# Kernel tuning notes

Measured on AMD Instinct MI355X. Metric: run time of the kernel, lower is better.

Reference implementation:

```python
"""One inference step of a 4-layer hybrid decoder trunk (YOCO-style dual path).

Layers 0..N_A-1: pre-RMSNorm gated DeltaNet (short causal conv on q/k/v, per-head
data-dependent decay, delta rule) + pre-RMSNorm SwiGLU FFN.
One shared K/V is projected from RMSNorm of the residual stream after the last
A layer (including its FFN). Layers N_A..DEPTH-1: pre-RMSNorm sliding-window GQA
(window 128, learned per-head sinks, shared T5 relative-position bias) reading
that shared K/V with their own query projections + SwiGLU FFN. Final RMSNorm.

Inputs:
  x_prompt    (BATCH, SEQ, D_MODEL)        new sequences, positions 0..SEQ-1
  x_sample    (DEC_BATCH, DEC_SEQ, D_MODEL) new tokens at PAST_LEN..PAST_LEN+DEC_SEQ-1
  state_delta (N_A_LAYERS, DEC_BATCH, DN_V_HEADS, DN_HEAD_DIM, DN_HEAD_DIM) delta-rule states
  state_conv  (N_A_LAYERS, DEC_BATCH, DN_CONV_W-1, DN_CONV_DIM) last pre-conv q/k/v rows
  cache_k_win (DEC_BATCH, WINDOW, SWA_KV_HEADS, SWA_HEAD_DIM) shared keys of last WINDOW positions
  cache_v_win (DEC_BATCH, WINDOW, SWA_KV_HEADS, SWA_HEAD_DIM) shared values of last WINDOW positions
  + weights.
Returns the tuple:
  (y_prompt (BATCH, SEQ, D_MODEL), y_sample (DEC_BATCH, DEC_SEQ, D_MODEL),
   state_delta_prompt (N_A_LAYERS, BATCH, DN_V_HEADS, DN_HEAD_DIM, DN_HEAD_DIM),
   state_conv_prompt (N_A_LAYERS, BATCH, DN_CONV_W-1, DN_CONV_DIM),
   cache_k_win_prompt (BATCH, WINDOW, SWA_KV_HEADS, SWA_HEAD_DIM),
   cache_v_win_prompt (BATCH, WINDOW, SWA_KV_HEADS, SWA_HEAD_DIM),
   state_delta_sample, state_conv_sample, cache_k_win_sample, cache_v_win_sample)
  with the sample entries shaped like the corresponding inputs (leading dim DEC_BATCH).
"""
import math
import jax, jax.numpy as jnp
from jax import lax

D_MODEL = 2048
BATCH = 4
SEQ = 2048
DEPTH = 4
DEC_BATCH = 32
DEC_SEQ = 1

N_A_LAYERS = DEPTH // 2
N_B_LAYERS = DEPTH - N_A_LAYERS
DN_HEAD_DIM = 128
DN_QK_HEADS = D_MODEL // 128
DN_V_HEADS = 2 * DN_QK_HEADS
DN_KEY_DIM = DN_QK_HEADS * DN_HEAD_DIM
DN_VAL_DIM = DN_V_HEADS * DN_HEAD_DIM
DN_CONV_DIM = 2 * DN_KEY_DIM + DN_VAL_DIM
DN_CONV_W = 4
DN_CHUNK = 64
DN_IN_DIM = DN_CONV_DIM + DN_VAL_DIM + 2 * DN_V_HEADS
SWA_HEAD_DIM = 64
SWA_HEADS = D_MODEL // SWA_HEAD_DIM
SWA_KV_HEADS = SWA_HEADS // 8
SWA_GROUP = SWA_HEADS // SWA_KV_HEADS
SWA_Q_DIM = SWA_HEADS * SWA_HEAD_DIM
SWA_KV_DIM = SWA_KV_HEADS * SWA_HEAD_DIM
WINDOW = 128
ATTN_SCALE = SWA_HEAD_DIM ** -0.5
REL_BUCKETS = 32
REL_MAX_DIST = 128
D_FF = -(-8 * D_MODEL // (3 * 256)) * 256
EPS = 1e-6


def rms_norm(x, g):
    x32 = x.astype(jnp.float32)
    y = x32 * lax.rsqrt(jnp.mean(x32 * x32, axis=-1, keepdims=True) + EPS)
    return (y * g.astype(jnp.float32)).astype(x.dtype)


def l2_normalize(x):
    x32 = x.astype(jnp.float32)
    return x32 * lax.rsqrt(jnp.sum(x32 * x32, axis=-1, keepdims=True) + EPS)


def swiglu_ffn(h, w_gate_up, w_down):
    gate, up = jnp.split(h @ w_gate_up, 2, axis=-1)
    return (jax.nn.silu(gate) * up) @ w_down


def gated_delta_chunked(q, k, v, g, beta):
    '''Exact chunked (WY) form of the per-token gated delta rule, zero initial state.
    q,k,v: (B,L,H,d) f32; g (log decay), beta: (B,L,H). Returns o (B,L,H,dv), S (B,H,dk,dv).'''
    B, L, H, dk = q.shape
    dv = v.shape[-1]
    C = DN_CHUNK
    N = L // C
    def to_chunks(t):
        return jnp.moveaxis(t.reshape((B, N, C, H) + t.shape[3:]), 3, 1)
    q, k, v, g, beta = (to_chunks(t) for t in (q, k, v, g, beta))
    gc = jnp.cumsum(g, axis=-1)
    idx = jnp.arange(C)
    incl = idx[:, None] >= idx[None, :]
    strict = idx[:, None] > idx[None, :]
    diff = gc[..., :, None] - gc[..., None, :]
    decay = jnp.where(incl, jnp.exp(jnp.where(incl, diff, 0.0)), 0.0)
    kb = k * beta[..., None]
    a_mat = jnp.where(strict, jnp.einsum('bhnid,bhnjd->bhnij', kb, k) * decay, 0.0)
    eye = jnp.eye(C, dtype=jnp.float32)
    t_mat = lax.linalg.triangular_solve(a_mat + eye, jnp.broadcast_to(eye, a_mat.shape),
                                        left_side=True, lower=True)
    u = t_mat @ (v * beta[..., None])
    w = t_mat @ (kb * jnp.exp(gc)[..., None])
    intra = jnp.einsum('bhnid,bhnjd->bhnij', q, k) * decay
    g_last = gc[..., -1]
    q_dec = q * jnp.exp(gc)[..., None]
    k_dec = k * jnp.exp(g_last[..., None] - gc)[..., None]

    def chunk_step(S, xs):
        u_n, w_n, q_n, intra_n, k_n, gl_n = xs
        v_new = u_n - w_n @ S
        o_n = q_n @ S + intra_n @ v_new
        S = S * jnp.exp(gl_n)[..., None, None] + jnp.einsum('bhcd,bhce->bhde', k_n, v_new)
        return S, o_n

    xs = tuple(jnp.moveaxis(t, 2, 0) for t in (u, w, q_dec, intra, k_dec, g_last))
    S0 = jnp.zeros((B, H, dk, dv), jnp.float32)
    S, o = lax.scan(chunk_step, S0, xs)
    o = jnp.moveaxis(o, 0, 2).reshape(B, H, L, dv).transpose(0, 2, 1, 3)
    return o, S


def gated_delta_recurrent(q, k, v, g, beta, S0):
    '''Per-token gated delta rule from carried state S0 (B,H,dk,dv).'''
    def token_step(S, xs):
        q_t, k_t, v_t, g_t, b_t = xs
        S = S * jnp.exp(g_t)[..., None, None]
        kv_mem = jnp.einsum('bhde,bhd->bhe', S, k_t)
        S = S + jnp.einsum('bhd,bhe->bhde', k_t, (v_t - kv_mem) * b_t[..., None])
        return S, jnp.einsum('bhde,bhd->bhe', S, q_t)
    xs = tuple(jnp.moveaxis(t, 1, 0) for t in (q, k, v, g, beta))
    S, o = lax.scan(token_step, S0, xs)
    return jnp.moveaxis(o, 0, 1), S


def deltanet_mixer(h, conv_prev, S0, w_in, conv_w, a_log, dt_bias, gnorm, w_out):
    '''h: normed input (B,L,D). conv_prev/S0 None for new sequences.'''
    B, L, _ = h.shape
    proj = h @ w_in
    o1 = DN_CONV_DIM
    o2 = o1 + DN_VAL_DIM
    o3 = o2 + DN_V_HEADS
    qkv_raw, z, b_raw, a_raw = proj[..., :o1], proj[..., o1:o2], proj[..., o2:o3], proj[..., o3:]
    if conv_prev is None:
        prev = jnp.zeros((B, DN_CONV_W - 1, DN_CONV_DIM), qkv_raw.dtype)
    else:
        prev = conv_prev.astype(qkv_raw.dtype)
    x_ext = jnp.concatenate([prev, qkv_raw], axis=1)
    conv = x_ext[:, 0:L] * conv_w[0]
    for j in range(1, DN_CONV_W):
        conv = conv + x_ext[:, j:j + L] * conv_w[j]
    qkv = jax.nn.silu(conv)
    rep = DN_V_HEADS // DN_QK_HEADS
    q = qkv[..., :DN_KEY_DIM].reshape(B, L, DN_QK_HEADS, DN_HEAD_DIM)
    k = qkv[..., DN_KEY_DIM:2 * DN_KEY_DIM].reshape(B, L, DN_QK_HEADS, DN_HEAD_DIM)
    v = qkv[..., 2 * DN_KEY_DIM:].reshape(B, L, DN_V_HEADS, DN_HEAD_DIM).astype(jnp.float32)
    q = jnp.repeat(l2_normalize(q) * DN_HEAD_DIM ** -0.5, rep, axis=2)
    k = jnp.repeat(l2_normalize(k), rep, axis=2)
    beta = jax.nn.sigmoid(b_raw.astype(jnp.float32))
    g = -jnp.exp(a_log.astype(jnp.float32)) * jax.nn.softplus(a_raw.astype(jnp.float32) + dt_bias.astype(jnp.float32))
    if S0 is None:
        o, S = gated_delta_chunked(q, k, v, g, beta)
    else:
        o, S = gated_delta_recurrent(q, k, v, g, beta, S0.astype(jnp.float32))
    z = z.reshape(B, L, DN_V_HEADS, DN_HEAD_DIM).astype(jnp.float32)
    o = rms_norm(o, gnorm) * jax.nn.silu(z)
    y = o.astype(h.dtype).reshape(B, L, DN_VAL_DIM) @ w_out
    return y, x_ext[:, -(DN_CONV_W - 1):], S


def t5_bucket(dist):
    '''Causal T5 bucketing of distance q_pos - k_pos >= 0 into REL_BUCKETS buckets.'''
    d = jnp.maximum(dist, 0)
    max_exact = REL_BUCKETS // 2
    large = max_exact + (jnp.log(jnp.maximum(d, max_exact).astype(jnp.float32) / max_exact)
                         / math.log(REL_MAX_DIST / max_exact)
                         * (REL_BUCKETS - max_exact)).astype(jnp.int32)
    return jnp.where(d < max_exact, d, jnp.minimum(large, REL_BUCKETS - 1))


def sink_attention(q, k, v, dist, valid, rel_bias, sinks):
    '''q (...,Tq,KV,G,hd), k/v (...,Tk,KV,hd), dist (Tq,Tk), valid broadcastable to scores.'''
    s = jnp.einsum('...qkgd,...ckd->...kgqc', q, k, preferred_element_type=jnp.float32) * ATTN_SCALE
    bias = jnp.moveaxis(rel_bias[t5_bucket(dist)], -1, 0).reshape((SWA_KV_HEADS, SWA_GROUP) + dist.shape)
    s = jnp.where(valid, s + bias.astype(jnp.float32), -jnp.inf)
    sink = sinks.astype(jnp.float32).reshape(SWA_KV_HEADS, SWA_GROUP)[:, :, None, None]
    m = jnp.maximum(jnp.max(s, axis=-1, keepdims=True), sink)
    p = jnp.exp(s - m)
    p = p / (jnp.sum(p, axis=-1, keepdims=True) + jnp.exp(sink - m))
    return jnp.einsum('...kgqc,...ckd->...qkgd', p.astype(v.dtype), v)


def swa_prompt(q, k, v, rel_bias, sinks):
    '''Banded blocks: query block n reads key blocks n-1 and n. q (B,L,KV,G,hd), k/v (B,L,KV,hd).'''
    B, L = q.shape[:2]
    nb = L // WINDOW
    qb = q.reshape(B, nb, WINDOW, SWA_KV_HEADS, SWA_GROUP, SWA_HEAD_DIM)
    pad = ((0, 0), (WINDOW, 0), (0, 0), (0, 0))
    kp = jnp.pad(k, pad).reshape(B, nb + 1, WINDOW, SWA_KV_HEADS, SWA_HEAD_DIM)
    vp = jnp.pad(v, pad).reshape(B, nb + 1, WINDOW, SWA_KV_HEADS, SWA_HEAD_DIM)
    kb = jnp.concatenate([kp[:, :-1], kp[:, 1:]], axis=2)
    vb = jnp.concatenate([vp[:, :-1], vp[:, 1:]], axis=2)
    qi = jnp.arange(WINDOW)[:, None]
    ci = jnp.arange(2 * WINDOW)[None, :]
    dist = qi + WINDOW - ci
    key_pos = jnp.arange(nb)[:, None, None] * WINDOW - WINDOW + ci
    valid = (dist >= 0) & (dist < WINDOW) & (key_pos >= 0)
    o = sink_attention(qb, kb, vb, dist, valid[:, None, None], rel_bias, sinks)
    return o.reshape(B, L, SWA_Q_DIM)


def swa_sample(q, k_all, v_all, rel_bias, sinks):
    '''q (B,T,KV,G,hd); k_all/v_all (B,WINDOW+T,KV,hd) = window buffer followed by new rows.'''
    B, T = q.shape[:2]
    Tk = k_all.shape[1]
    qi = jnp.arange(T)[:, None]
    ci = jnp.arange(Tk)[None, :]
    dist = qi + (Tk - T) - ci
    valid = (dist >= 0) & (dist < WINDOW)
    o = sink_attention(q, k_all, v_all, dist, valid, rel_bias, sinks)
    return o.reshape(B, T, SWA_Q_DIM)


def trunk(x, prompt, state_delta, state_conv, cache_k_win, cache_v_win,
          norm_mix, norm_ffn, w_in_a, conv_w_a, a_log, dt_bias, gnorm_a, w_out_a,
          norm_kv, w_kv, w_q_b, w_o_b, sinks, rel_bias, w_gate_up, w_down, norm_final):
    B, L, _ = x.shape
    new_delta, new_conv = [], []
    for i in range(N_A_LAYERS):
        h = rms_norm(x, norm_mix[i])
        y, conv_buf, S = deltanet_mixer(h, None if prompt else state_conv[i],
                                        None if prompt else state_delta[i],
                                        w_in_a[i], conv_w_a[i], a_log[i], dt_bias[i],
                                        gnorm_a[i], w_out_a[i])
        x = x + y
        x = x + swiglu_ffn(rms_norm(x, norm_ffn[i]), w_gate_up[i], w_down[i])
        new_delta.append(S)
        new_conv.append(conv_buf)
    kv = rms_norm(x, norm_kv) @ w_kv
    k_new = kv[..., :SWA_KV_DIM].reshape(B, L, SWA_KV_HEADS, SWA_HEAD_DIM)
    v_new = kv[..., SWA_KV_DIM:].reshape(B, L, SWA_KV_HEADS, SWA_HEAD_DIM)
    if prompt:
        k_all, v_all = k_new, v_new
    else:
        k_all = jnp.concatenate([cache_k_win.astype(k_new.dtype), k_new], axis=1)
        v_all = jnp.concatenate([cache_v_win.astype(v_new.dtype), v_new], axis=1)
    for j in range(N_B_LAYERS):
        i = N_A_LAYERS + j
        h = rms_norm(x, norm_mix[i])
        q = (h @ w_q_b[j]).reshape(B, L, SWA_KV_HEADS, SWA_GROUP, SWA_HEAD_DIM)
        if prompt:
            o = swa_prompt(q, k_all, v_all, rel_bias, sinks[j])
        else:
            o = swa_sample(q, k_all, v_all, rel_bias, sinks[j])
        x = x + o @ w_o_b[j]
        x = x + swiglu_ffn(rms_norm(x, norm_ffn[i]), w_gate_up[i], w_down[i])
    y = rms_norm(x, norm_final)
    return y, jnp.stack(new_delta), jnp.stack(new_conv), k_all[:, -WINDOW:], v_all[:, -WINDOW:]


def setup_inputs(seed: int = 0) -> dict:
    key = jax.random.key(seed)
    ks = jax.random.split(key, 24)
    def nrm(k, shape, scale):
        return jax.random.normal(k, shape, jnp.float32) * scale
    D = D_MODEL
    dt = jnp.exp(jax.random.uniform(ks[11], (N_A_LAYERS, DN_V_HEADS), jnp.float32,
                                    minval=math.log(1e-3), maxval=math.log(1e-1)))
    return {
        'x_prompt': nrm(ks[0], (BATCH, SEQ, D), 1.0),
        'x_sample': nrm(ks[1], (DEC_BATCH, DEC_SEQ, D), 1.0),
        'state_delta': nrm(ks[2], (N_A_LAYERS, DEC_BATCH, DN_V_HEADS, DN_HEAD_DIM, DN_HEAD_DIM), 0.05),
        'state_conv': nrm(ks[3], (N_A_LAYERS, DEC_BATCH, DN_CONV_W - 1, DN_CONV_DIM), 1.0),
        'cache_k_win': nrm(ks[4], (DEC_BATCH, WINDOW, SWA_KV_HEADS, SWA_HEAD_DIM), 1.0),
        'cache_v_win': nrm(ks[5], (DEC_BATCH, WINDOW, SWA_KV_HEADS, SWA_HEAD_DIM), 1.0),
        'norm_mix': 1.0 + nrm(ks[6], (DEPTH, D), 0.05),
        'norm_ffn': 1.0 + nrm(ks[7], (DEPTH, D), 0.05),
        'w_in_a': nrm(ks[8], (N_A_LAYERS, D, DN_IN_DIM), D ** -0.5),
        'conv_w_a': nrm(ks[9], (N_A_LAYERS, DN_CONV_W, DN_CONV_DIM), DN_CONV_W ** -0.5),
        'a_log': jnp.log(jax.random.uniform(ks[10], (N_A_LAYERS, DN_V_HEADS), jnp.float32, minval=1.0, maxval=16.0)),
        'dt_bias': dt + jnp.log(-jnp.expm1(-dt)),
        'gnorm_a': 1.0 + nrm(ks[12], (N_A_LAYERS, DN_HEAD_DIM), 0.05),
        'w_out_a': nrm(ks[13], (N_A_LAYERS, DN_VAL_DIM, D), DN_VAL_DIM ** -0.5),
        'norm_kv': 1.0 + nrm(ks[14], (D,), 0.05),
        'w_kv': nrm(ks[15], (D, 2 * SWA_KV_DIM), D ** -0.5),
        'w_q_b': nrm(ks[16], (N_B_LAYERS, D, SWA_Q_DIM), D ** -0.5),
        'w_o_b': nrm(ks[17], (N_B_LAYERS, SWA_Q_DIM, D), SWA_Q_DIM ** -0.5),
        'sinks': nrm(ks[18], (N_B_LAYERS, SWA_HEADS), 0.5),
        'rel_bias': nrm(ks[19], (REL_BUCKETS, SWA_HEADS), 0.5),
        'w_gate_up': nrm(ks[20], (DEPTH, D, 2 * D_FF), D ** -0.5),
        'w_down': nrm(ks[21], (DEPTH, D_FF, D), D_FF ** -0.5),
        'norm_final': 1.0 + nrm(ks[22], (D,), 0.05),
    }


def reference(x_prompt, x_sample, state_delta, state_conv, cache_k_win, cache_v_win,
              norm_mix, norm_ffn, w_in_a, conv_w_a, a_log, dt_bias, gnorm_a, w_out_a,
              norm_kv, w_kv, w_q_b, w_o_b, sinks, rel_bias, w_gate_up, w_down, norm_final):
    y_prompt, delta_p, conv_p, k_win_p, v_win_p = trunk(
        x_prompt, True, None, None, None, None,
        norm_mix, norm_ffn, w_in_a, conv_w_a, a_log, dt_bias, gnorm_a, w_out_a,
        norm_kv, w_kv, w_q_b, w_o_b, sinks, rel_bias, w_gate_up, w_down, norm_final)
    y_sample, delta_s, conv_s, k_win_s, v_win_s = trunk(
        x_sample, False, state_delta, state_conv, cache_k_win, cache_v_win,
        norm_mix, norm_ffn, w_in_a, conv_w_a, a_log, dt_bias, gnorm_a, w_out_a,
        norm_kv, w_kv, w_q_b, w_o_b, sinks, rel_bias, w_gate_up, w_down, norm_final)
    return (y_prompt, y_sample, delta_p, conv_p, k_win_p, v_win_p, delta_s, conv_s, k_win_s, v_win_s)
```

## Files before the change

### kernel.hip

```cpp
#include <hip/hip_runtime.h>
#include <cstdio>
#include <cstdint>
#include <cmath>
namespace pg8 {
#define PG8_LAS __attribute__((address_space(3)))
typedef unsigned short bf16_t;
typedef short bf16x8 __attribute__((ext_vector_type(8)));
typedef float f32x4 __attribute__((ext_vector_type(4)));
typedef unsigned u32x4 __attribute__((ext_vector_type(4)));
constexpr int BM = 256, BK = 64, HALF = 128, HTB = HALF * BK * 2  , STAGE_BYTES = 8 * HTB, NXCD = 8, WGM = 8;

__host__ __device__ __forceinline__ int lds_byte(int r, int c) { const int st = (r >> 4) * 2 + (c >> 5), rr = r & 15, cc = c & 31, ob = rr * 64 + cc * 2; return st * 1024 + (ob ^ (((ob >> 9) & 1) << 5)); }
__host__ __device__ __forceinline__ void stage_rc(int b, int& R, int& C) { const int st = b / 1024, sb = b % 1024, swz = sb ^ (((sb >> 9) & 1) << 5); R = (st >> 1) * 16 + swz / 64; C = (st & 1) * 32 + (swz % 64) / 2; }
__host__ __device__ __forceinline__ int perm32(int rho) { const int n = rho >> 4, i = rho & 15; return 8 * (i >> 2) + 4 * n + (i & 3); }

struct Unit { int pm, pn; };
struct Gemm { const bf16_t* A; const bf16_t* Bt; int M, N, K; };

struct StaticOrder {
    int nM, nN, nwg, G, c;
    __host__ __device__ void init(int M, int N, int G_, int c_) { nM = M / BM; nN = N / BM; nwg = nM * nN; G = G_; c = c_; }
    __host__ __device__ bool next(int i, Unit& u) const {
        const long L = (long)i * G + c; if (L >= nwg) return false;
        int wgid = (int)L; { const int q = nwg / NXCD, r = nwg % NXCD, xcd = wgid % NXCD, off = wgid / NXCD; wgid = (xcd < r ? xcd * (q + 1) : r * (q + 1) + (xcd - r) * q) + off; }
        const int nig = WGM * nN, gid = wgid / nig, fm = gid * WGM, gsz = (nM - fm) < WGM ? (nM - fm) : WGM;
        u.pm = fm + ((wgid % nig) % gsz); u.pn = (wgid % nig) / gsz; return true;
    }
    __device__ __forceinline__ void a_ready(const Unit&) const {}
    __device__ __forceinline__ void done(const Unit&) const {}
};

__device__ __forceinline__ unsigned cvt_pk_bf16(float lo, float hi) { unsigned r; asm volatile("v_cvt_pk_bf16_f32 %0, %1, %2" : "=v"(r) : "v"(lo), "v"(hi)); return r; }
typedef float f32x2 __attribute__((ext_vector_type(2)));
template <class Epi, class Sched, bool ALIGN_EPI = false, bool SP2 = false>
__device__ __forceinline__ void gemm_phase(PG8_LAS unsigned char* lds, const Gemm g, const Sched& S, const Epi& E) {
    int tid = threadIdx.x; asm volatile("" : "+v"(tid));
    const int wid = __builtin_amdgcn_readfirstlane(tid >> 6), lane = tid & 63, wr = wid >> 2, wc = wid & 3, fr = lane & 15, fq = lane >> 4;
    const int K = g.K, nt = K / BK;
    unsigned voffA[2], voffB[2];
#pragma unroll
    for (int i = 0; i < 2; ++i) { int R, C; stage_rc(tid * 16 + i * 8192, R, C); const int Rb = Epi::PERM ? ((R & ~31) + perm32(R & 31)) : R;
        voffA[i] = (unsigned)(R * K + C) * 2u; voffB[i] = (unsigned)(Rb * K + C) * 2u; }
    const size_t kstep = (size_t)(BK * 2);
    const size_t hstep = (size_t)HALF * K * 2;
    const size_t tstep = 2 * hstep;
    const unsigned ldsw = (unsigned)wid * 1024u;
    const int aoff = lds_byte(wr * 64 + fr, fq * 8), boff = lds_byte(wc * 32 + fr, fq * 8);
#define PG8_SA(b, h) (((b) * 2 + (h)) * HTB)
#define PG8_SB(b, h) ((4 + (b) * 2 + (h)) * HTB)
#define PG8_STAGE(bufoff, gbase, voff) do { _Pragma("unroll") for (int _i = 0; _i < 2; ++_i) \
        __builtin_amdgcn_global_load_lds((const unsigned*)((const char*)(gbase) + (voff)[_i]), (PG8_LAS unsigned*)(lds + (bufoff) + ldsw + _i * 8192), 16, 0, 0); } while (0)
#define PG8_LDA(dst, b, h) do { _Pragma("unroll") for (int m = 0; m < 4; ++m) _Pragma("unroll") for (int k = 0; k < 2; ++k) dst[m][k] = *(const PG8_LAS bf16x8*)(lds + PG8_SA(b, h) + aoff + m * 2048 + k * 1024); } while (0)
#define PG8_LDB(dst, b, h) do { _Pragma("unroll") for (int n = 0; n < 2; ++n) _Pragma("unroll") for (int k = 0; k < 2; ++k) dst[n][k] = *(const PG8_LAS bf16x8*)(lds + PG8_SB(b, h) + boff + n * 2048 + k * 1024); } while (0)
#define PG8_MMA(ai, bj, At, Bt) do { __builtin_amdgcn_s_setprio(1); _Pragma("unroll") for (int m = 0; m < 4; ++m) _Pragma("unroll") for (int n = 0; n < 2; ++n) _Pragma("unroll") for (int k = 0; k < 2; ++k) \
        acc[ai][bj][m][n] = __builtin_amdgcn_mfma_f32_16x16x32_bf16(Bt[n][k], At[m][k], acc[ai][bj][m][n], 0, 0, 0); __builtin_amdgcn_s_setprio(0); } while (0)
#define PG8_WAIT_V(n) asm volatile("s_waitcnt vmcnt(" #n ")" ::: "memory")
#define PG8_WAIT_L(n) asm volatile("s_waitcnt lgkmcnt(" #n ")" ::: "memory")
#define PG8_BAR __builtin_amdgcn_s_barrier()
#define PG8_SCHED __builtin_amdgcn_sched_barrier(0)
    Unit cur, nxt; int ui = 0;
    if (!S.next(0, cur)) return;
    f32x4 acc[2][2][4][2];
#pragma unroll
    for (int a = 0; a < 2; ++a)
#pragma unroll
        for (int b = 0; b < 2; ++b)
#pragma unroll
            for (int m = 0; m < 4; ++m)
#pragma unroll
                for (int n = 0; n < 2; ++n) acc[a][b][m][n] = (f32x4){0.f, 0.f, 0.f, 0.f};
    bf16x8 At[4][2], B0[2][2], B1[2][2];
    const char* cA = (const char*)g.A + (size_t)cur.pm * tstep; const char* cB = (const char*)g.Bt + (size_t)cur.pn * tstep;
    S.a_ready(cur);
    if constexpr (SP2) {
        PG8_STAGE(PG8_SB(0, 0), cB, voffB); PG8_STAGE(PG8_SB(0, 1), cB + hstep, voffB); PG8_STAGE(PG8_SA(0, 0), cA, voffA); PG8_STAGE(PG8_SA(0, 1), cA + hstep, voffA);
        if (wr == 1) PG8_BAR;
        PG8_WAIT_V(2); PG8_BAR;
        PG8_STAGE(PG8_SB(1, 0), cB + kstep, voffB); PG8_STAGE(PG8_SA(1, 0), cA + kstep, voffA); PG8_STAGE(PG8_SB(1, 1), cB + hstep + kstep, voffB);
        PG8_WAIT_V(6); PG8_BAR;
    } else {
        PG8_STAGE(PG8_SB(0, 0), cB, voffB); PG8_STAGE(PG8_SA(0, 0), cA, voffA); PG8_STAGE(PG8_SB(0, 1), cB + hstep, voffB); PG8_STAGE(PG8_SA(0, 1), cA + hstep, voffA);
        if (wr == 1) PG8_BAR;
        PG8_WAIT_V(4); PG8_BAR;
        PG8_STAGE(PG8_SB(1, 0), cB + kstep, voffB); PG8_STAGE(PG8_SA(1, 0), cA + kstep, voffA); PG8_STAGE(PG8_SB(1, 1), cB + hstep + kstep, voffB);
        PG8_WAIT_V(6); PG8_BAR;
    }
    for (;;) {
        const bool has_next = S.next(ui + 1, nxt);
        const char* nA = has_next ? (const char*)g.A + (size_t)nxt.pm * tstep : cA; const char* nB = has_next ? (const char*)g.Bt + (size_t)nxt.pn * tstep : cB;
        for (int t = 0; t < nt; t += 2) {
            const bool last = (t == nt - 2);
            const char* a1 = cA + (size_t)(t + 1) * kstep;
            const char* a2 = last ? nA : cA + (size_t)(t + 2) * kstep; const char* b2 = last ? nB : cB + (size_t)(t + 2) * kstep;
            const char* a3 = a2 + kstep; const char* b3 = b2 + kstep;
            if (last && has_next) S.a_ready(nxt);
            if constexpr (SP2) {
            PG8_LDB(B0, 0, 0); PG8_LDB(B1, 0, 1); PG8_SCHED; PG8_LDA(At, 0, 0); PG8_STAGE(PG8_SA(1, 1), a1 + hstep, voffA);
            PG8_WAIT_V(8); PG8_WAIT_L(0); PG8_BAR; PG8_MMA(0, 0, At, B0); PG8_MMA(0, 1, At, B1); PG8_BAR; PG8_SCHED;
            PG8_LDA(At, 0, 1); PG8_STAGE(PG8_SB(0, 0), b2, voffB); PG8_STAGE(PG8_SB(0, 1), b2 + hstep, voffB); PG8_STAGE(PG8_SA(0, 0), a2, voffA);
            PG8_WAIT_V(8); PG8_WAIT_L(0); PG8_BAR; PG8_MMA(1, 0, At, B0); PG8_MMA(1, 1, At, B1); PG8_BAR; PG8_SCHED;
            PG8_LDB(B0, 1, 0); PG8_LDB(B1, 1, 1); PG8_SCHED; PG8_LDA(At, 1, 0); PG8_STAGE(PG8_SA(0, 1), a2 + hstep, voffA);
            PG8_WAIT_V(8); PG8_WAIT_L(0); PG8_BAR; PG8_MMA(0, 0, At, B0); PG8_MMA(0, 1, At, B1); PG8_BAR; PG8_SCHED;
            PG8_LDA(At, 1, 1); PG8_STAGE(PG8_SB(1, 0), b3, voffB); PG8_STAGE(PG8_SB(1, 1), b3 + hstep, voffB); PG8_STAGE(PG8_SA(1, 0), a3, voffA);
            PG8_WAIT_V(8); PG8_WAIT_L(0); PG8_BAR; PG8_MMA(1, 0, At, B0); PG8_MMA(1, 1, At, B1); PG8_BAR; PG8_SCHED;
            } else {
            PG8_LDB(B0, 0, 0); PG8_SCHED; PG8_LDA(At, 0, 0); PG8_STAGE(PG8_SA(1, 1), a1 + hstep, voffA);
            PG8_WAIT_L(8); PG8_BAR; PG8_WAIT_L(0); PG8_MMA(0, 0, At, B0); PG8_BAR; PG8_SCHED;
            PG8_LDB(B1, 0, 1); PG8_STAGE(PG8_SB(0, 0), b2, voffB);
            PG8_BAR; PG8_WAIT_L(0); PG8_MMA(0, 1, At, B1); PG8_BAR;
            PG8_LDA(At, 0, 1); PG8_STAGE(PG8_SA(0, 0), a2, voffA);
            PG8_BAR; PG8_WAIT_L(0); PG8_MMA(1, 0, At, B0); PG8_BAR; PG8_SCHED;
            PG8_STAGE(PG8_SB(0, 1), b2 + hstep, voffB);
            PG8_WAIT_V(6); PG8_BAR; PG8_MMA(1, 1, At, B1); PG8_BAR;
            PG8_LDB(B0, 1, 0); PG8_SCHED; PG8_LDA(At, 1, 0); PG8_STAGE(PG8_SA(0, 1), a2 + hstep, voffA);
            PG8_WAIT_L(8); PG8_BAR; PG8_WAIT_L(0); PG8_MMA(0, 0, At, B0); PG8_BAR; PG8_SCHED;
            PG8_LDB(B1, 1, 1); PG8_STAGE(PG8_SB(1, 0), b3, voffB);
            PG8_BAR; PG8_WAIT_L(0); PG8_MMA(0, 1, At, B1); PG8_BAR;
            PG8_LDA(At, 1, 1); PG8_STAGE(PG8_SA(1, 0), a3, voffA);
            PG8_BAR; PG8_WAIT_L(0); PG8_MMA(1, 0, At, B0); PG8_BAR; PG8_SCHED;
            PG8_STAGE(PG8_SB(1, 1), b3 + hstep, voffB);
            PG8_WAIT_V(6); PG8_BAR; PG8_MMA(1, 1, At, B1); PG8_BAR;
            }
        }
        if constexpr (ALIGN_EPI) { if (wr == 0) PG8_BAR; }
        if constexpr (!Epi::AFTER_DRAIN) { E(acc, cur, wr, wc, fr, fq); S.done(cur); }
        if (!has_next) break;
#pragma unroll
        for (int a = 0; a < 2; ++a)
#pragma unroll
            for (int b = 0; b < 2; ++b)
#pragma unroll
                for (int m = 0; m < 4; ++m)
#pragma unroll
                    for (int n = 0; n < 2; ++n) acc[a][b][m][n] = (f32x4){0.f, 0.f, 0.f, 0.f};
        cur = nxt; cA = nA; cB = nB; ++ui;
        if constexpr (ALIGN_EPI) { if (wr == 1) PG8_BAR; }
    }
    PG8_WAIT_V(0);
    if constexpr (!ALIGN_EPI) { if (wr == 0) PG8_BAR; }
    PG8_BAR;
    if constexpr (Epi::AFTER_DRAIN) { E.fused(acc, cur, wr, wc, fr, fq, lds, wid, lane); S.done(cur); }
#undef PG8_SA
#undef PG8_SB
#undef PG8_STAGE
#undef PG8_LDA
#undef PG8_LDB
#undef PG8_MMA
#undef PG8_WAIT_V
#undef PG8_WAIT_L
#undef PG8_BAR
#undef PG8_SCHED
}
}

constexpr int D = 2048, BATCH = 4, SEQ = 2048, MP = BATCH * SEQ, SB = 32;
constexpr int INW = 12288, INDIM = 12352, CONVD = 8192, VALD = 4096, FF = 5632, GU = 2 * FF;
constexpr int NCH = 32;
constexpr float EPS = 1e-6f;
constexpr float LOG2E = 1.4426950408889634f;
constexpr float QSCALE = 0.125f * LOG2E;
constexpr int NWAVES = 8, NTHR = 512;

constexpr size_t MiB = 1u << 20;
constexpr size_t WS_CTL = 0, CTL_ZERO_BYTES = 4 * MiB;
constexpr size_t WS_WIN = 4 * MiB;
constexpr size_t WS_WBA = 100 * MiB;
constexpr size_t WS_WOUT = 101 * MiB;
constexpr size_t WS_WGU = 133 * MiB;
constexpr size_t WS_WDN = 309 * MiB;
constexpr size_t WS_WQKV = 397 * MiB;
constexpr size_t WS_WQ1 = 407 * MiB;
constexpr size_t WS_WO = 415 * MiB;
constexpr size_t WS_X = 431 * MiB;
constexpr size_t WS_XB = 495 * MiB;
constexpr size_t WS_PROJ = 527 * MiB;
constexpr size_t WS_BETA = 719 * MiB;
constexpr size_t WS_G = 720 * MiB;
constexpr size_t WS_PREPA = 721 * MiB;
constexpr size_t WS_PREPU = 945 * MiB;
constexpr size_t WS_EGL = 1009 * MiB;
constexpr size_t WS_OG = 1010 * MiB;
constexpr size_t WS_MID = 1074 * MiB;
constexpr size_t WS_Q = 1162 * MiB;
constexpr size_t WS_K = 1194 * MiB;
constexpr size_t WS_VT = 1198 * MiB;
constexpr size_t WS_AO = 1202 * MiB;
constexpr size_t WS_SMP = 1234 * MiB;
constexpr size_t WS_SSQP = 1242 * MiB;
constexpr size_t WS_SSQSP = 1251 * MiB;
constexpr size_t WS_END = 1252 * MiB;
constexpr size_t SM_XS = 0;
constexpr size_t SM_XSB = 262144;
constexpr size_t SM_PROJS = 393216;
constexpr size_t SM_QKVS = 2 * MiB;
constexpr size_t SM_BETAS = 3 * MiB;
constexpr size_t SM_GS = 3 * MiB + 4096;
constexpr size_t SM_OGS = 3 * MiB + 8192;
constexpr size_t SM_MIDS = 4 * MiB;
constexpr size_t SM_QS = 5 * MiB;
constexpr size_t SM_KVS = 5 * MiB + 262144;
constexpr size_t SM_AOS = 6 * MiB;
constexpr int CW_BAR = 4096;
constexpr int CW_SSQ = 16384;
constexpr int CW_SSQS = 16384 + 9 * 8192;
constexpr int PREPA_REC = 57344, PREPU_REC = 16384;

constexpr int LDS_BYTES = 147456, MISC_OFF = LDS_BYTES - 256;

#define GAS __attribute__((address_space(1)))
#define LAS __attribute__((address_space(3)))
typedef unsigned short bf16_t;
typedef unsigned u32x4 __attribute__((ext_vector_type(4)));
typedef unsigned u32x2 __attribute__((ext_vector_type(2)));
typedef float f32x4 __attribute__((ext_vector_type(4)));
typedef float f32x16 __attribute__((ext_vector_type(16)));
typedef short bf16x8 __attribute__((ext_vector_type(8)));
typedef short bf16x4 __attribute__((ext_vector_type(4)));
#define LDS_WAIT() asm volatile("s_waitcnt lgkmcnt(0)" ::: "memory")
#define VM_WAIT() asm volatile("s_waitcnt vmcnt(0)" ::: "memory")
#define MFMA16(a, b, c) __builtin_amdgcn_mfma_f32_16x16x32_bf16((a), (b), (c), 0, 0, 0)
#define MFMA32(a, b, c) __builtin_amdgcn_mfma_f32_32x32x16_bf16((a), (b), (c), 0, 0, 0)

__device__ __forceinline__ float bf2f(bf16_t v) { return __uint_as_float((unsigned)v << 16); }
typedef float f32x2_t __attribute__((ext_vector_type(2))); typedef __bf16 bf16x2_t __attribute__((ext_vector_type(2)));
__device__ __forceinline__ unsigned pk2(float lo, float hi) { const f32x2_t v = {lo, hi}; const bf16x2_t b = __builtin_convertvector(v, bf16x2_t); return __builtin_bit_cast(unsigned, b); }
__device__ __forceinline__ bf16_t f2bf(float f) { return (bf16_t)(pk2(f, 0.f) & 0xffffu); }
__device__ __forceinline__ float fast_exp2(float x) { return __builtin_amdgcn_exp2f(x); }
__device__ __forceinline__ float fast_exp(float x) { return __builtin_amdgcn_exp2f(x * LOG2E); }
__device__ __forceinline__ float fast_rcp(float x) { return __builtin_amdgcn_rcpf(x); }
__device__ __forceinline__ float silu_f(float x) { return x * fast_rcp(1.0f + fast_exp(-x)); }
__device__ __forceinline__ float rinv_of(float ssq) { return 1.0f / sqrtf(ssq * (1.0f / D) + EPS); }
__device__ __forceinline__ float wave_sum(float v) {
#pragma unroll
    for (int o = 1; o < 64; o <<= 1) v += __shfl_xor(v, o);
    return v;
}
__device__ __forceinline__ float rinv_row4(const float* ssqp, int row, int fq) {
    const f32x4* p = (const f32x4*)(ssqp + (size_t)row * 32 + 8 * fq); const f32x4 a = p[0], b = p[1];
    float s = ((a[0] + a[1]) + (a[2] + a[3])) + ((b[0] + b[1]) + (b[2] + b[3]));
    s += __shfl_xor(s, 16); s += __shfl_xor(s, 32);
    return rinv_of(s);
}
__device__ __forceinline__ float rinv_row_full(const float* ssqp, int row) {
    const f32x4* p = (const f32x4*)(ssqp + (size_t)row * 32); float s = 0.f;
#pragma unroll
    for (int i = 0; i < 8; ++i) { const f32x4 a = p[i]; s += (a[0] + a[1]) + (a[2] + a[3]); }
    return rinv_of(s);
}
__device__ __forceinline__ int crow32(int r, int hi) { return (r & 3) + 8 * (r >> 2) + 4 * hi; }

namespace pg8 {
struct EpiProj {
    static constexpr bool PERM = true, AFTER_DRAIN = false;
    bf16_t* O; int ldc; const float* ssq; int silu_from;
    __device__ __forceinline__ void operator()(const f32x4 (&acc)[2][2][4][2], const Unit& u, int wr, int wc, int fr, int fq) const {
        asm volatile("" : "+v"(fr), "+v"(fq));
        const int row0 = u.pm * BM + wr * 64 + fr, col0 = u.pn * BM + wc * 32 + 8 * fq;
#pragma unroll
        for (int ai = 0; ai < 2; ++ai)
#pragma unroll
            for (int m = 0; m < 4; ++m) { const int row = row0 + ai * HALF + m * 16; const float ri = rinv_row4(ssq, row, fq); bf16_t* rowp = O + (size_t)row * ldc + col0;
#pragma unroll
                for (int bj = 0; bj < 2; ++bj) { f32x4 v0 = acc[ai][bj][m][0] * ri, v1 = acc[ai][bj][m][1] * ri;
                    if (u.pn >= silu_from) {
#pragma unroll
                        for (int e = 0; e < 4; ++e) { v0[e] = silu_f(v0[e]); v1[e] = silu_f(v1[e]); } }
                    u32x4 w; w.x = cvt_pk_bf16(v0[0], v0[1]); w.y = cvt_pk_bf16(v0[2], v0[3]); w.z = cvt_pk_bf16(v1[0], v1[1]); w.w = cvt_pk_bf16(v1[2], v1[3]);
                    *(u32x4*)(rowp + bj * HALF) = w; } }
    }
};
struct EpiRes {
    static constexpr bool PERM = true, AFTER_DRAIN = false;
    const float* base; float* X; bf16_t* XB; float* ssq;
    __device__ __forceinline__ void operator()(const f32x4 (&acc)[2][2][4][2], const Unit& u, int wr, int wc, int fr, int fq) const {
        asm volatile("" : "+v"(fr), "+v"(fq));
        const int row0 = u.pm * BM + wr * 64 + fr, col0 = u.pn * BM + wc * 32 + 8 * fq;
#pragma unroll
        for (int ai = 0; ai < 2; ++ai)
#pragma unroll
            for (int m = 0; m < 4; ++m) { const int row = row0 + ai * HALF + m * 16; const size_t off = (size_t)row * D + col0; float s = 0.f;
#pragma unroll
                for (int bj = 0; bj < 2; ++bj) { const f32x4 b0 = *(const f32x4*)(base + off + bj * HALF), b1 = *(const f32x4*)(base + off + bj * HALF + 4);
                    const f32x4 v0 = acc[ai][bj][m][0] + b0, v1 = acc[ai][bj][m][1] + b1;
                    *(f32x4*)(X + off + bj * HALF) = v0; *(f32x4*)(X + off + bj * HALF + 4) = v1;
                    u32x4 w; w.x = cvt_pk_bf16(v0[0], v0[1]); w.y = cvt_pk_bf16(v0[2], v0[3]); w.z = cvt_pk_bf16(v1[0], v1[1]); w.w = cvt_pk_bf16(v1[2], v1[3]);
                    *(u32x4*)(XB + off + bj * HALF) = w;
                    s += (v0[0] * v0[0] + v0[1] * v0[1]) + (v0[2] * v0[2] + v0[3] * v0[3]) + (v1[0] * v1[0] + v1[1] * v1[1]) + (v1[2] * v1[2] + v1[3] * v1[3]); }
                s += __shfl_xor(s, 16); s += __shfl_xor(s, 32);
                if (fq == 0) ssq[(size_t)row * 32 + u.pn * 4 + wc] = s; }
    }
};
struct EpiSwiglu {
    static constexpr bool PERM = true, AFTER_DRAIN = false;
    bf16_t* O; const float* ssq;
    __device__ __forceinline__ void operator()(const f32x4 (&acc)[2][2][4][2], const Unit& u, int wr, int wc, int fr, int fq) const {
        asm volatile("" : "+v"(fr), "+v"(fq));
        const int row0 = u.pm * BM + wr * 64 + fr, col0 = u.pn * HALF + wc * 32 + 8 * fq;
#pragma unroll
        for (int ai = 0; ai < 2; ++ai)
#pragma unroll
            for (int m = 0; m < 4; ++m) { const int row = row0 + ai * HALF + m * 16; const float ri = rinv_row4(ssq, row, fq); float o[8];
#pragma unroll
                for (int n = 0; n < 2; ++n)
#pragma unroll
                    for (int e = 0; e < 4; ++e) { const float g = acc[ai][0][m][n][e] * ri, up = acc[ai][1][m][n][e] * ri; o[4 * n + e] = silu_f(g) * up; }
                u32x4 w; w.x = cvt_pk_bf16(o[0], o[1]); w.y = cvt_pk_bf16(o[2], o[3]); w.z = cvt_pk_bf16(o[4], o[5]); w.w = cvt_pk_bf16(o[6], o[7]);
                *(u32x4*)(O + (size_t)row * FF + col0) = w; }
    }
};
struct EpiQKV {
    static constexpr bool PERM = true, AFTER_DRAIN = false;
    bf16_t* Q; bf16_t* KB; bf16_t* VT; float* kwin; float* vwin; const float* ssq;
    __device__ __forceinline__ void operator()(const f32x4 (&acc)[2][2][4][2], const Unit& u, int wr, int wc, int fr, int fq) const {
        asm volatile("" : "+v"(fr), "+v"(fq));
        const int row0 = u.pm * BM + wr * 64 + fr, cl0 = wc * 32 + 8 * fq;
#pragma unroll
        for (int ai = 0; ai < 2; ++ai)
#pragma unroll
            for (int m = 0; m < 4; ++m) { const int row = row0 + ai * HALF + m * 16; const float ri = rinv_row4(ssq, row, fq); const int b = row >> 11, t = row & 2047;
#pragma unroll
                for (int bj = 0; bj < 2; ++bj) { const f32x4 v0 = acc[ai][bj][m][0] * ri, v1 = acc[ai][bj][m][1] * ri; const int cl = cl0 + bj * HALF;
                    if (u.pn < 8) {
                        u32x4 w; w.x = cvt_pk_bf16(v0[0], v0[1]); w.y = cvt_pk_bf16(v0[2], v0[3]); w.z = cvt_pk_bf16(v1[0], v1[1]); w.w = cvt_pk_bf16(v1[2], v1[3]);
                        *(u32x4*)(Q + (size_t)row * D + u.pn * BM + cl) = w;
                    } else if (u.pn == 8) {
                        u32x4 w; w.x = cvt_pk_bf16(v0[0], v0[1]); w.y = cvt_pk_bf16(v0[2], v0[3]); w.z = cvt_pk_bf16(v1[0], v1[1]); w.w = cvt_pk_bf16(v1[2], v1[3]);
                        *(u32x4*)(KB + (size_t)row * 256 + cl) = w;
                        if (t >= SEQ - 128) { float* o = kwin + ((size_t)(b * 128 + t - (SEQ - 128))) * 256 + cl; *(f32x4*)o = v0; *(f32x4*)(o + 4) = v1; }
                    } else {
                        const float vv[8] = {v0[0], v0[1], v0[2], v0[3], v1[0], v1[1], v1[2], v1[3]};
#pragma unroll
                        for (int e = 0; e < 8; ++e) { const int c = cl + e; VT[((size_t)(b * 4 + (c >> 6)) * 64 + (c & 63)) * SEQ + t] = (bf16_t)(cvt_pk_bf16(vv[e], 0.f) & 0xffffu); }
                        if (t >= SEQ - 128) { float* o = vwin + ((size_t)(b * 128 + t - (SEQ - 128))) * 256 + cl; *(f32x4*)o = v0; *(f32x4*)(o + 4) = v1; }
                    } } }
    }
};
}

__device__ __forceinline__ void tr_item(const float* __restrict__ src, int ld, int col0, int K, int k0, bf16_t* __restrict__ dst, int drow0,
                                        const float* __restrict__ gain, float scale, LAS float* scr, int lane) {
#pragma unroll 4
    for (int i = 0; i < 16; ++i) {
        const int kk = 4 * i + (lane >> 4);
        const f32x4 v = *(const f32x4*)(src + (size_t)(k0 + kk) * ld + col0 + 4 * (lane & 15));
        const float g = gain ? gain[k0 + kk] * scale : scale;
        LAS float* p = scr + kk * 65 + 4 * (lane & 15);
        p[0] = v[0] * g; p[1] = v[1] * g; p[2] = v[2] * g; p[3] = v[3] * g;
    }
    LDS_WAIT();
#pragma unroll
    for (int j = 0; j < 8; ++j) {
        const int idx = j * 64 + lane, n = idx >> 3, kc = idx & 7;
        const LAS float* s = scr + (8 * kc) * 65 + n;
        u32x4 o; o.x = pk2(s[0], s[65]); o.y = pk2(s[2 * 65], s[3 * 65]); o.z = pk2(s[4 * 65], s[5 * 65]); o.w = pk2(s[6 * 65], s[7 * 65]);
        *(u32x4*)(dst + (size_t)(drow0 + n) * K + k0 + 8 * kc) = o;
    }
    LDS_WAIT();
}

__device__ __forceinline__ void row_to_bf16(const float* __restrict__ xrow, bf16_t* __restrict__ orow, float* ssq_out, int npart, int lane) {
    const f32x4* xr = (const f32x4*)xrow + lane;
    f32x4 v[8]; float s = 0.f;
#pragma unroll
    for (int j = 0; j < 8; ++j) { v[j] = xr[64 * j]; s += (v[j][0] * v[j][0] + v[j][1] * v[j][1]) + (v[j][2] * v[j][2] + v[j][3] * v[j][3]); }
    s = wave_sum(s);
    if (lane < npart) ssq_out[lane] = lane == 0 ? s : 0.f;
    u32x2* o8 = (u32x2*)orow + lane;
#pragma unroll
    for (int j = 0; j < 8; ++j) { u32x2 w; w.x = pk2(v[j][0], v[j][1]); w.y = pk2(v[j][2], v[j][3]); o8[64 * j] = w; }
}

template <bool PAIR, class F>
__device__ __forceinline__ void skinny_unit(const bf16_t* __restrict__ A, int lda, const bf16_t* __restrict__ B0, const bf16_t* __restrict__ B1, int ldb, int K,
                                            LAS float* red, int wid, int lane, int tid, F&& epi) {
    asm volatile("" : "+v"(tid), "+v"(lane));
    const int kw = K >> 3, kbeg = wid * kw;
    f32x16 acc0, acc1;
#pragma unroll
    for (int r = 0; r < 16; ++r) { acc0[r] = 0.f; acc1[r] = 0.f; }
    const bf16_t* ap = A + (size_t)(lane & 31) * lda + kbeg + 8 * (lane >> 5);
    const bf16_t* bp0 = B0 + (size_t)(lane & 31) * ldb + kbeg + 8 * (lane >> 5);
    const bf16_t* bp1 = (PAIR ? B1 : B0) + (size_t)(lane & 31) * ldb + kbeg + 8 * (lane >> 5);
#pragma unroll 4
    for (int k = 0; k < kw; k += 16) {
        const bf16x8 a = *(const bf16x8*)(ap + k);
        const bf16x8 b0 = *(const bf16x8*)(bp0 + k);
        acc0 = MFMA32(a, b0, acc0);
        if (PAIR) { const bf16x8 b1 = *(const bf16x8*)(bp1 + k); acc1 = MFMA32(a, b1, acc1); }
    }
#pragma unroll
    for (int r = 0; r < 16; ++r) { red[((wid * 2 + 0) * 16 + r) * 64 + lane] = acc0[r]; if (PAIR) red[((wid * 2 + 1) * 16 + r) * 64 + lane] = acc1[r]; }
    __syncthreads();
#pragma unroll
    for (int q = 0; q < 2; ++q) {
        const int e = tid + 512 * q, r = e >> 6, ln = e & 63;
        float v0 = 0.f, v1 = 0.f;
#pragma unroll
        for (int w = 0; w < 8; ++w) { v0 += red[((w * 2 + 0) * 16 + r) * 64 + ln]; if (PAIR) v1 += red[((w * 2 + 1) * 16 + r) * 64 + ln]; }
        epi(crow32(r, ln >> 5), ln & 31, v0, v1);
    }
    __syncthreads();
}

constexpr int PL_QN = 0, PL_KN = 18432, PL_KT = 36864, PL_VT = 55296, PL_AM = 92160, PL_TAB = 126976;
constexpr int PL_T = 0, PL_TP = 18432;
constexpr int NAT_LD = 136, TR_LD = 72, AM_LD = 68;


__host__ __device__ constexpr int ti_q(int idx) { int q = 0; while ((q + 1) * (q + 2) / 2 <= idx) ++q; return q; }
template <int IDX> __device__ __forceinline__ void ti_load(const LAS float* A, f32x4 (&buf)[4][4]) {
    constexpr int q = ti_q(IDX), g = IDX - q * (q + 1) / 2;
#pragma unroll
    for (int r = 0; r < 4; ++r) buf[IDX % 4][r] = *(const LAS f32x4*)(A + (4 * q + r) * AM_LD + 4 * g);
}
template <int IDX, int END> __device__ __forceinline__ void ti_prologue(const LAS float* A, f32x4 (&buf)[4][4]) {
    if constexpr (IDX < END) { ti_load<IDX>(A, buf); ti_prologue<IDX + 1, END>(A, buf); }
}
template <int IDX, int END, int DEPTH> __device__ __forceinline__ void ti_steps(const LAS float* A, f32x4 (&buf)[4][4], float (&t)[64], float (&acc)[4], int c) {
    if constexpr (IDX < END) {
        constexpr int q = ti_q(IDX), g = IDX - q * (q + 1) / 2;
        __builtin_amdgcn_sched_barrier(0);
        if constexpr (g == 0) {
#pragma unroll
            for (int r = 0; r < 4; ++r) acc[r] = (c == 4 * q + r) ? 1.f : 0.f;
        }
        if constexpr (g < q) {
#pragma unroll
            for (int r = 0; r < 4; ++r) { const f32x4 av = buf[IDX % 4][r]; acc[r] -= (av[0] * t[4 * g] + av[1] * t[4 * g + 1]) + (av[2] * t[4 * g + 2] + av[3] * t[4 * g + 3]); }
        } else {
            const f32x4 a1 = buf[IDX % 4][1], a2 = buf[IDX % 4][2], a3 = buf[IDX % 4][3];
            const float t0 = acc[0];
            const float t1 = acc[1] - a1[0] * t0;
            const float t2 = acc[2] - (a2[0] * t0 + a2[1] * t1);
            const float t3 = acc[3] - ((a3[0] * t0 + a3[1] * t1) + a3[2] * t2);
            t[4 * q] = t0; t[4 * q + 1] = t1; t[4 * q + 2] = t2; t[4 * q + 3] = t3;
        }
        __builtin_amdgcn_sched_barrier(0);
        if constexpr (IDX + DEPTH < END) ti_load<IDX + DEPTH>(A, buf);
        ti_steps<IDX + 1, END, DEPTH>(A, buf, t, acc, c);
    }
}

struct PrepArgs { const bf16_t* proj; const float* beta; const float* g; const float* convw; unsigned char* prepa; unsigned char* prepu; float* egl; float* conv_p; };

__device__ __forceinline__ void prep_unit(const PrepArgs& P, LAS unsigned char* lds, int b, int kh, int n, int tid, int wid, int lane) {
    asm volatile("" : "+v"(tid), "+v"(lane));
    LAS bf16_t* QN = (LAS bf16_t*)(lds + PL_QN); LAS bf16_t* KN = (LAS bf16_t*)(lds + PL_KN);
    LAS bf16_t* KT = (LAS bf16_t*)(lds + PL_KT); LAS bf16_t* VTt = (LAS bf16_t*)(lds + PL_VT);
    LAS float* AM = (LAS float*)(lds + PL_AM); LAS float* TAB = (LAS float*)(lds + PL_TAB);
    const int r0 = b * SEQ + n * 64;
    if (wid < 2) {
        const int hv = 2 * kh + wid;
        float gv = P.g[(size_t)(r0 + lane) * 32 + hv];
#pragma unroll
        for (int o = 1; o < 64; o <<= 1) { const float t = __shfl_up(gv, o); if (lane >= o) gv += t; }
        TAB[wid * 64 + lane] = gv;
        TAB[128 + wid * 64 + lane] = P.beta[(size_t)(r0 + lane) * 32 + hv];
    }
    __syncthreads();
    {
        const int t = tid;
        const int gcol = t < 128 ? kh * 128 + t : (t < 256 ? 2048 + kh * 128 + (t - 128) : 4096 + kh * 256 + (t - 256));
        const float c0 = P.convw[gcol], c1 = P.convw[CONVD + gcol], c2 = P.convw[2 * CONVD + gcol], c3 = P.convw[3 * CONVD + gcol];
        const bf16_t* pp = P.proj + (size_t)r0 * INW + gcol;
        float w0 = 0.f, w1 = 0.f, w2 = 0.f;
        if (n > 0) { w0 = bf2f(pp[-3 * (long)INW]); w1 = bf2f(pp[-2 * (long)INW]); w2 = bf2f(pp[-(long)INW]); }
        const int vh = (t - 256) >> 7;
        bf16_t rawb[64];
#pragma unroll
        for (int j = 0; j < 64; ++j) rawb[j] = pp[(size_t)j * INW];
#pragma unroll
        for (int jb = 0; jb < 8; ++jb) {
            float raw[8];
#pragma unroll
            for (int e = 0; e < 8; ++e) raw[e] = bf2f(rawb[jb * 8 + e]);
            float ov[8];
#pragma unroll
            for (int e = 0; e < 8; ++e) { const float cv = w0 * c0 + w1 * c1 + w2 * c2 + raw[e] * c3; ov[e] = silu_f(cv); w0 = w1; w1 = w2; w2 = raw[e]; }
            if (t < 256) {
                LAS bf16_t* nat = (t < 128 ? QN : KN) + (t & 127);
#pragma unroll
                for (int e = 0; e < 8; ++e) nat[(jb * 8 + e) * NAT_LD] = f2bf(ov[e]);
                if (t >= 128) { u32x4 w; w.x = pk2(ov[0], ov[1]); w.y = pk2(ov[2], ov[3]); w.z = pk2(ov[4], ov[5]); w.w = pk2(ov[6], ov[7]);
                    *(LAS u32x4*)(KT + (t - 128) * TR_LD + jb * 8) = w; }
            } else {
                const LAS float* bt = TAB + 128 + vh * 64 + jb * 8;
                u32x4 w; w.x = pk2(ov[0] * bt[0], ov[1] * bt[1]); w.y = pk2(ov[2] * bt[2], ov[3] * bt[3]); w.z = pk2(ov[4] * bt[4], ov[5] * bt[5]); w.w = pk2(ov[6] * bt[6], ov[7] * bt[7]);
                *(LAS u32x4*)(VTt + (t - 256) * TR_LD + jb * 8) = w;
            }
            if (n == NCH - 1 && jb == 7) {
#pragma unroll
                for (int e = 5; e < 8; ++e) P.conv_p[((size_t)b * 3 + (e - 5)) * CONVD + gcol] = raw[e];
            }
        }
    }
    __syncthreads();
    {
        const int arr = tid >> 8, row = (tid >> 2) & 63, part = tid & 3;
        const LAS bf16_t* p = (arr ? KN : QN) + row * NAT_LD + part * 32;
        float s = 0.f;
#pragma unroll
        for (int c = 0; c < 4; ++c) { const bf16x8 v = *(const LAS bf16x8*)(p + c * 8);
#pragma unroll
            for (int e = 0; e < 8; ++e) { const float f = bf2f((bf16_t)v[e]); s += f * f; } }
        s += __shfl_xor(s, 1); s += __shfl_xor(s, 2);
        if (part == 0) TAB[256 + arr * 64 + row] = 1.0f / sqrtf(s + EPS);
    }
    __syncthreads();
    const int m16 = lane & 15, q4 = lane >> 4;
    unsigned char* recA0 = P.prepa + (size_t)((b * 32 + 2 * kh) * NCH + n) * PREPA_REC;
    const size_t hstrideA = (size_t)NCH * PREPA_REC;
    {
        const int half = wid >> 2, it = wid & 3;
        f32x4 acc[4];
#pragma unroll
        for (int jt = 0; jt < 4; ++jt) acc[jt] = (f32x4){0.f, 0.f, 0.f, 0.f};
        if (half == 0) {
#pragma unroll
            for (int s = 0; s < 4; ++s) { const bf16x8 bq = *(const LAS bf16x8*)(QN + (16 * it + m16) * NAT_LD + 32 * s + 8 * q4);
#pragma unroll
                for (int jt = 0; jt < 4; ++jt) { const bf16x8 ak = *(const LAS bf16x8*)(KN + (16 * jt + m16) * NAT_LD + 32 * s + 8 * q4); acc[jt] = MFMA16(ak, bq, acc[jt]); } }
            const int i = 16 * it + m16; const float rqi = TAB[256 + i] * 0.08838834764831845f;
#pragma unroll
            for (int h = 0; h < 2; ++h) { const float gci = TAB[h * 64 + i];
#pragma unroll
                for (int s = 0; s < 2; ++s) { float o[8];
#pragma unroll
                    for (int e = 0; e < 8; ++e) { const int jt = 2 * s + (e >> 2), j = 16 * jt + 4 * q4 + (e & 3);
                        const float dec = fast_exp(gci - TAB[h * 64 + j]); o[e] = (i >= j) ? acc[jt][e & 3] * rqi * TAB[320 + j] * dec : 0.f; }
                    u32x4 w; w.x = pk2(o[0], o[1]); w.y = pk2(o[2], o[3]); w.z = pk2(o[4], o[5]); w.w = pk2(o[6], o[7]);
                    *(u32x4*)(recA0 + h * hstrideA + (48 + it * 2 + s) * 1024 + lane * 16) = w; } }
        } else {
#pragma unroll
            for (int s = 0; s < 4; ++s) { const bf16x8 ai = *(const LAS bf16x8*)(KN + (16 * it + m16) * NAT_LD + 32 * s + 8 * q4);
#pragma unroll
                for (int jt = 0; jt < 4; ++jt) { const bf16x8 bk = *(const LAS bf16x8*)(KN + (16 * jt + m16) * NAT_LD + 32 * s + 8 * q4); acc[jt] = MFMA16(ai, bk, acc[jt]); } }
#pragma unroll
            for (int jt = 0; jt < 4; ++jt) { const int j = 16 * jt + m16; const float rkj = TAB[320 + j];
#pragma unroll
                for (int e = 0; e < 4; ++e) { const int i = 16 * it + 4 * q4 + e; const float base = acc[jt][e] * rkj * TAB[320 + i];
#pragma unroll
                    for (int h = 0; h < 2; ++h) { const float dec = fast_exp(TAB[h * 64 + i] - TAB[h * 64 + j]);
                        AM[h * 64 * AM_LD + i * AM_LD + j] = (i > j) ? base * TAB[128 + h * 64 + i] * dec : 0.f; } } }
        }
        {
            const int h = wid >> 2, mt = wid & 3, i = 16 * mt + m16;
            const float sc = TAB[256 + i] * 0.08838834764831845f * fast_exp(TAB[h * 64 + i]);
#pragma unroll
            for (int s = 0; s < 4; ++s) {
                const bf16x4 lo = *(const LAS bf16x4*)(QN + i * NAT_LD + 32 * s + 4 * q4), hi = *(const LAS bf16x4*)(QN + i * NAT_LD + 32 * s + 16 + 4 * q4);
                u32x4 w; w.x = pk2(bf2f((bf16_t)lo[0]) * sc, bf2f((bf16_t)lo[1]) * sc); w.y = pk2(bf2f((bf16_t)lo[2]) * sc, bf2f((bf16_t)lo[3]) * sc);
                w.z = pk2(bf2f((bf16_t)hi[0]) * sc, bf2f((bf16_t)hi[1]) * sc); w.w = pk2(bf2f((bf16_t)hi[2]) * sc, bf2f((bf16_t)hi[3]) * sc);
                *(u32x4*)(recA0 + h * hstrideA + (16 + mt * 4 + s) * 1024 + lane * 16) = w;
            }
        }
    }
    __syncthreads();
    asm volatile("" : "+v"(lane));
    if (wid < 2) {
        const int h = wid, c = lane;
        const LAS float* A = AM + h * 64 * AM_LD;
        float t[64];
        constexpr int TIDEPTH = 4, NGRP = 136;
        f32x4 buf[TIDEPTH][4];
        ti_prologue<0, TIDEPTH>(A, buf);
        float acc[4];
        ti_steps<0, NGRP, TIDEPTH>(A, buf, t, acc, c);
        const float scc = -TAB[320 + c] * TAB[128 + h * 64 + c] * fast_exp(TAB[h * 64 + c]);
        LAS bf16_t* T = (LAS bf16_t*)(lds + PL_T + h * 9216); LAS bf16_t* TP = (LAS bf16_t*)(lds + PL_TP + h * 9216);
#pragma unroll
        for (int i = 0; i < 64; ++i) { T[i * TR_LD + c] = f2bf(t[i]); TP[i * TR_LD + c] = f2bf(t[i] * scc); }
    } else {
        for (int f = wid - 2; f < 32; f += 6) {
            const int h = f >> 4, mt = (f >> 1) & 7, s = f & 1, d = 16 * mt + m16;
            const float glast = TAB[h * 64 + 63];
            const bf16x4 lo = *(const LAS bf16x4*)(KT + d * TR_LD + 32 * s + 4 * q4), hi = *(const LAS bf16x4*)(KT + d * TR_LD + 32 * s + 16 + 4 * q4);
            float o[8];
#pragma unroll
            for (int e = 0; e < 8; ++e) { const int j = 32 * s + 16 * (e >> 2) + 4 * q4 + (e & 3);
                o[e] = bf2f((bf16_t)(e < 4 ? lo[e & 3] : hi[e & 3])) * TAB[320 + j] * fast_exp(glast - TAB[h * 64 + j]); }
            u32x4 w; w.x = pk2(o[0], o[1]); w.y = pk2(o[2], o[3]); w.z = pk2(o[4], o[5]); w.w = pk2(o[6], o[7]);
            *(u32x4*)(recA0 + h * hstrideA + (32 + mt * 2 + s) * 1024 + lane * 16) = w;
        }
    }
    __syncthreads();
    {
        asm volatile("" : "+v"(lane)); const int m16 = lane & 15, q4 = lane >> 4;
        const int h = wid >> 2, it = wid & 3;
        const LAS bf16_t* T = (const LAS bf16_t*)(lds + PL_T + h * 9216); const LAS bf16_t* TP = (const LAS bf16_t*)(lds + PL_TP + h * 9216);
        bf16x8 tp[2], tt[2];
#pragma unroll
        for (int s = 0; s < 2; ++s) { tp[s] = *(const LAS bf16x8*)(TP + (16 * it + m16) * TR_LD + 32 * s + 8 * q4); tt[s] = *(const LAS bf16x8*)(T + (16 * it + m16) * TR_LD + 32 * s + 8 * q4); }
        unsigned char* recA = recA0 + h * hstrideA;
#pragma unroll
        for (int sp = 0; sp < 4; ++sp) {
            f32x4 a0 = (f32x4){0.f, 0.f, 0.f, 0.f}, a1 = a0;
#pragma unroll
            for (int s = 0; s < 2; ++s) {
                const bf16x8 k0 = *(const LAS bf16x8*)(KT + (32 * sp + m16) * TR_LD + 32 * s + 8 * q4), k1 = *(const LAS bf16x8*)(KT + (32 * sp + 16 + m16) * TR_LD + 32 * s + 8 * q4);
                a0 = MFMA16(k0, tp[s], a0); a1 = MFMA16(k1, tp[s], a1);
            }
            u32x4 w; w.x = pk2(a0[0], a0[1]); w.y = pk2(a0[2], a0[3]); w.z = pk2(a1[0], a1[1]); w.w = pk2(a1[2], a1[3]);
            *(u32x4*)(recA + (it * 4 + sp) * 1024 + lane * 16) = w;
        }
        unsigned char* recU = P.prepu + (size_t)((b * 32 + 2 * kh + h) * NCH + n) * PREPU_REC;
#pragma unroll
        for (int et = 0; et < 8; ++et) {
            f32x4 a = (f32x4){0.f, 0.f, 0.f, 0.f};
#pragma unroll
            for (int s = 0; s < 2; ++s) { const bf16x8 bv = *(const LAS bf16x8*)(VTt + (h * 128 + 16 * et + m16) * TR_LD + 32 * s + 8 * q4); a = MFMA16(tt[s], bv, a); }
            u32x2 w; w.x = pk2(a[0], a[1]); w.y = pk2(a[2], a[3]);
            *(u32x2*)(recU + (et * 4 + it) * 512 + lane * 8) = w;
        }
        if (tid < 2) P.egl[(b * 32 + 2 * kh + tid) * NCH + n] = fast_exp(TAB[tid * 64 + 63]);
    }
    __syncthreads();
}

#define BAR_LDS() do { asm volatile("s_waitcnt lgkmcnt(0)" ::: "memory"); __builtin_amdgcn_s_barrier(); asm volatile("" ::: "memory"); } while (0)

__device__ __forceinline__ float row16_sum(float v) {
    v += __builtin_bit_cast(float, __builtin_amdgcn_update_dpp(0, __builtin_bit_cast(int, v), 0x128, 0xf, 0xf, false));
    v += __builtin_bit_cast(float, __builtin_amdgcn_update_dpp(0, __builtin_bit_cast(int, v), 0x124, 0xf, 0xf, false));
    v += __builtin_bit_cast(float, __builtin_amdgcn_update_dpp(0, __builtin_bit_cast(int, v), 0x122, 0xf, 0xf, false));
    v += __builtin_bit_cast(float, __builtin_amdgcn_update_dpp(0, __builtin_bit_cast(int, v), 0x121, 0xf, 0xf, false));
    return v;
}
#define SCHED_FENCE() __builtin_amdgcn_sched_barrier(0)
struct ScanArgs { const unsigned char* prepa; const unsigned char* prepu; const float* egl; const bf16_t* proj; const float* gnorm; bf16_t* og; float* delta_out; int xf; };

__device__ __forceinline__ void scan_unit(const ScanArgs& P, LAS unsigned char* lds, int b, int hv, int tid, int wid, int lane) {
    asm volatile("" : "+v"(tid), "+v"(lane));
    const int m16 = lane & 15, q4 = lane >> 4;
    const unsigned char* recA = P.prepa + (size_t)((b * 32 + hv) * NCH) * PREPA_REC;
    const unsigned char* recU = P.prepu + (size_t)((b * 32 + hv) * NCH) * PREPU_REC;
    const float* eglp = P.egl + (b * 32 + hv) * NCH;
    LAS float* part = (LAS float*)(lds + 114688);
    LAS bf16_t* ogb = (LAS bf16_t*)(lds + 116736);
    constexpr int OG_LD = 136;
    const float gn = P.gnorm[16 * wid + m16];
    const bf16_t* zrow = P.proj + (size_t)(b * SEQ) * INW + 8192 + hv * 128;
    bf16_t* ogrow = P.og + (size_t)(b * SEQ) * VALD + hv * 128;
    f32x4 S[8];
#pragma unroll
    for (int dt = 0; dt < 8; ++dt) S[dt] = (f32x4){0.f, 0.f, 0.f, 0.f};
#define SCAN_DMA(n_, stage_) do { _Pragma("unroll") for (int k_ = 0; k_ < 7; ++k_) \
        __builtin_amdgcn_global_load_lds((const unsigned*)(recA + (size_t)(n_) * PREPA_REC + (k_ * 8 + wid) * 1024 + lane * 16), \
                                         (LAS unsigned*)(lds + (stage_) * PREPA_REC + (k_ * 8 + wid) * 1024), 16, 0, 0); } while (0)
#define SCAN_OGFLUSH(n_) do { _Pragma("unroll") for (int k_ = 0; k_ < 2; ++k_) { const int p_ = tid + 512 * k_, r_ = p_ >> 4, c_ = (p_ & 15) * 8; \
        const u32x4 v_ = *(const LAS u32x4*)(ogb + r_ * OG_LD + c_); u32x4 w_; \
        _Pragma("unroll") for (int e_ = 0; e_ < 4; ++e_) { const unsigned a_ = v_[e_], z_ = zq[k_][e_]; \
            w_[e_] = pk2(__uint_as_float(a_ << 16) * __uint_as_float(z_ << 16), __uint_as_float(a_ & 0xffff0000u) * __uint_as_float(z_ & 0xffff0000u)); } \
        *(u32x4*)(ogrow + (size_t)((n_) * 64 + r_) * VALD + c_) = w_; } } while (0)
#define SCAN_ZLOAD(n_) do { _Pragma("unroll") for (int k_ = 0; k_ < 2; ++k_) { const int p_ = tid + 512 * k_, r_ = p_ >> 4, c_ = (p_ & 15) * 8; \
        zq[k_] = *(const u32x4*)(zrow + (size_t)((n_) * 64 + r_) * INW + c_); } } while (0)
    u32x4 zq[2];
    SCAN_DMA(0, 0);
    u32x2 un[4]; float egn;
#pragma unroll
    for (int mt = 0; mt < 4; ++mt) un[mt] = *(const u32x2*)(recU + (wid * 4 + mt) * 512 + lane * 8);
    egn = eglp[0];
#pragma unroll 1
    for (int n = 0; n < NCH; ++n) {
        __builtin_amdgcn_s_waitcnt(0x0F70); VM_WAIT(); BAR_LDS();
        const float egl = egn;
        f32x4 vn[4], o[4];
#pragma unroll
        for (int mt = 0; mt < 4; ++mt) vn[mt] = (f32x4){__uint_as_float(un[mt].x << 16), __uint_as_float(un[mt].x & 0xffff0000u), __uint_as_float(un[mt].y << 16), __uint_as_float(un[mt].y & 0xffff0000u)};
        SCHED_FENCE();
        if (n > 0 && !(P.xf & 16)) SCAN_OGFLUSH(n - 1);
        SCHED_FENCE();
        {
            const int nn = n + 1 < NCH ? n + 1 : NCH - 1;
            if (!(P.xf & 8)) SCAN_DMA(nn, (n + 1) & 1);
#pragma unroll
            for (int mt = 0; mt < 4; ++mt) un[mt] = *(const u32x2*)(recU + (size_t)nn * PREPU_REC + (wid * 4 + mt) * 512 + lane * 8);
            egn = eglp[nn];
            if (!(P.xf & 16)) SCAN_ZLOAD(n);
        }
        const LAS unsigned char* st = lds + (n & 1) * PREPA_REC + lane * 16;
        bf16x8 sb[4];
#pragma unroll
        for (int s = 0; s < 4; ++s) { u32x4 w; w.x = pk2(S[2 * s][0], S[2 * s][1]); w.y = pk2(S[2 * s][2], S[2 * s][3]); w.z = pk2(S[2 * s + 1][0], S[2 * s + 1][1]); w.w = pk2(S[2 * s + 1][2], S[2 * s + 1][3]);
            sb[s] = __builtin_bit_cast(bf16x8, w); }
#define LDF(i_) (*(const LAS bf16x8*)(st + (i_) * 1024))
        bf16x8 fa[8], fb[8];
#pragma unroll
        for (int s = 0; s < 4; ++s) { fa[s] = LDF(s); fa[4 + s] = LDF(16 + s); }
#pragma unroll
        for (int mt = 0; mt < 4; ++mt) {
            o[mt] = (f32x4){0.f, 0.f, 0.f, 0.f};
            if (mt < 3) {
#pragma unroll
                for (int s = 0; s < 4; ++s) { fb[s] = LDF((mt + 1) * 4 + s); fb[4 + s] = LDF(16 + (mt + 1) * 4 + s); }
            } else {
#pragma unroll
                for (int i = 0; i < 8; ++i) fb[i] = LDF(48 + i);
            }
            SCHED_FENCE();
#pragma unroll
            for (int s = 0; s < 4; ++s) { vn[mt] = MFMA16(fa[s], sb[s], vn[mt]); o[mt] = MFMA16(fa[4 + s], sb[s], o[mt]); }
            SCHED_FENCE();
#pragma unroll
            for (int i = 0; i < 8; ++i) fa[i] = fb[i];
        }
        bf16x8 vb[2];
#pragma unroll
        for (int sp = 0; sp < 2; ++sp) { u32x4 w; w.x = pk2(vn[2 * sp][0], vn[2 * sp][1]); w.y = pk2(vn[2 * sp][2], vn[2 * sp][3]); w.z = pk2(vn[2 * sp + 1][0], vn[2 * sp + 1][1]); w.w = pk2(vn[2 * sp + 1][2], vn[2 * sp + 1][3]);
            vb[sp] = __builtin_bit_cast(bf16x8, w); }
#pragma unroll
        for (int i = 0; i < 8; ++i) fb[i] = LDF(32 + i);
        SCHED_FENCE();
#pragma unroll
        for (int mt = 0; mt < 4; ++mt)
#pragma unroll
            for (int sp = 0; sp < 2; ++sp) o[mt] = MFMA16(fa[mt * 2 + sp], vb[sp], o[mt]);
        SCHED_FENCE();
#pragma unroll
        for (int i = 0; i < 8; ++i) fa[i] = LDF(40 + i);
#pragma unroll
        for (int mt = 0; mt < 4; ++mt)
#pragma unroll
            for (int jj = 0; jj < 4; ++jj) { const float s = row16_sum(o[mt][jj] * o[mt][jj]); if (m16 == 0) part[(16 * mt + 4 * q4 + jj) * 8 + wid] = s; }
        SCHED_FENCE();
#pragma unroll
        for (int dt = 0; dt < 4; ++dt) { S[dt] = S[dt] * egl;
#pragma unroll
            for (int sp = 0; sp < 2; ++sp) S[dt] = MFMA16(fb[dt * 2 + sp], vb[sp], S[dt]); }
#pragma unroll
        for (int dt = 4; dt < 8; ++dt) { S[dt] = S[dt] * egl;
#pragma unroll
            for (int sp = 0; sp < 2; ++sp) S[dt] = MFMA16(fa[(dt - 4) * 2 + sp], vb[sp], S[dt]); }
#undef LDF
        BAR_LDS();
        {
            LAS float* rtab = (LAS float*)(lds + 134144) + wid * 64;
            const f32x4 p0 = *(const LAS f32x4*)(part + lane * 8), p1 = *(const LAS f32x4*)(part + lane * 8 + 4);
            const float tot = ((p0[0] + p0[1]) + (p0[2] + p0[3])) + ((p1[0] + p1[1]) + (p1[2] + p1[3]));
            rtab[lane] = __builtin_amdgcn_rsqf(tot * (1.0f / 128.0f) + EPS);
            LDS_WAIT();
            f32x4 rv[4];
#pragma unroll
            for (int mt = 0; mt < 4; ++mt) rv[mt] = *(const LAS f32x4*)(rtab + 16 * mt + 4 * q4);
            SCHED_FENCE();
#pragma unroll
            for (int mt = 0; mt < 4; ++mt)
#pragma unroll
                for (int jj = 0; jj < 4; ++jj) ogb[(16 * mt + 4 * q4 + jj) * OG_LD + 16 * wid + m16] = f2bf(o[mt][jj] * rv[mt][jj] * gn);
        }
    }
    BAR_LDS();
    SCAN_OGFLUSH(NCH - 1);
#undef SCAN_DMA
#undef SCAN_OGFLUSH
#undef SCAN_ZLOAD
    float* so = P.delta_out + ((size_t)(b * 32 + hv) * 128) * 128 + 16 * wid + m16;
#pragma unroll
    for (int dt = 0; dt < 8; ++dt)
#pragma unroll
        for (int jj = 0; jj < 4; ++jj) so[(size_t)(16 * dt + 4 * q4 + jj) * 128] = S[dt][jj];
    VM_WAIT(); BAR_LDS();
}

struct SConvArgs { const float* projs; const float* sconv; const float* convw; const float* a_log; const float* dt_bias; float* qkvs; float* betas; float* gs; float* conv_s; };
__device__ __forceinline__ void sconv_item(const SConvArgs& P, int b, int cg, int lane) {
    float v[2];
#pragma unroll
    for (int hh = 0; hh < 2; ++hh) {
        const int c = cg * 128 + lane + 64 * hh;
        const float raw = P.projs[(size_t)b * INDIM + c];
        const float p0 = P.sconv[((size_t)b * 3 + 0) * CONVD + c], p1 = P.sconv[((size_t)b * 3 + 1) * CONVD + c], p2 = P.sconv[((size_t)b * 3 + 2) * CONVD + c];
        const float acc = p0 * P.convw[c] + p1 * P.convw[CONVD + c] + p2 * P.convw[2 * CONVD + c] + raw * P.convw[3 * CONVD + c];
        P.conv_s[((size_t)b * 3 + 0) * CONVD + c] = p1; P.conv_s[((size_t)b * 3 + 1) * CONVD + c] = p2; P.conv_s[((size_t)b * 3 + 2) * CONVD + c] = raw;
        v[hh] = acc / (1.0f + expf(-acc));
    }
    if (cg < 32) {
        const float s = wave_sum(v[0] * v[0] + v[1] * v[1]);
        float r = 1.0f / sqrtf(s + EPS); if (cg < 16) r *= 0.08838834764831845f;
        v[0] *= r; v[1] *= r;
    }
    P.qkvs[(size_t)b * CONVD + cg * 128 + lane] = v[0]; P.qkvs[(size_t)b * CONVD + cg * 128 + lane + 64] = v[1];
    if (cg == 0 && lane < 32) {
        const float braw = P.projs[(size_t)b * INDIM + 12288 + lane], araw = P.projs[(size_t)b * INDIM + 12320 + lane];
        const float xx = araw + P.dt_bias[lane]; const float sp = xx > 20.f ? xx : log1pf(expf(xx));
        P.betas[b * 32 + lane] = 1.0f / (1.0f + expf(-braw)); P.gs[b * 32 + lane] = -expf(P.a_log[lane]) * sp;
    }
}

struct SRecArgs { const float* qkvs; const float* betas; const float* gs; const float* projs; const float* gnorm; const float* S0; float* Sout; bf16_t* ogs; };
__device__ __forceinline__ void srec_unit(const SRecArgs& P, LAS unsigned char* lds, int b, int hv, int tid) {
    asm volatile("" : "+v"(tid));
    LAS float* qs = (LAS float*)lds; LAS float* ks = qs + 128; LAS float* red = qs + 256; LAS float* wsm = qs + 768;
    const int e = tid & 127, dq = tid >> 7, hk = hv >> 1;
    if (tid < 128) qs[tid] = P.qkvs[(size_t)b * CONVD + hk * 128 + tid]; else if (tid < 256) ks[tid - 128] = P.qkvs[(size_t)b * CONVD + 2048 + hk * 128 + (tid - 128)];
    const float ve = P.qkvs[(size_t)b * CONVD + 4096 + hv * 128 + e], beta = P.betas[b * 32 + hv], dec = expf(P.gs[b * 32 + hv]);
    const size_t sbase = ((size_t)(b * 32 + hv) * 128 + 32 * dq) * 128 + e;
    float S[32];
#pragma unroll
    for (int d = 0; d < 32; ++d) S[d] = P.S0[sbase + (size_t)d * 128];
    __syncthreads();
    float kvp = 0.f;
#pragma unroll
    for (int d = 0; d < 32; ++d) { S[d] *= dec; kvp += S[d] * ks[32 * dq + d]; }
    red[dq * 128 + e] = kvp;
    __syncthreads();
    const float kv = (red[e] + red[128 + e]) + (red[256 + e] + red[384 + e]);
    const float dl = (ve - kv) * beta;
    float op = 0.f;
#pragma unroll
    for (int d = 0; d < 32; ++d) { S[d] += ks[32 * dq + d] * dl; op += S[d] * qs[32 * dq + d]; }
    __syncthreads();
    red[dq * 128 + e] = op;
#pragma unroll
    for (int d = 0; d < 32; ++d) P.Sout[sbase + (size_t)d * 128] = S[d];
    __syncthreads();
    const float o = (red[e] + red[128 + e]) + (red[256 + e] + red[384 + e]);
    if (tid < 128) { const float s = wave_sum(o * o); if ((tid & 63) == 0) wsm[tid >> 6] = s; }
    __syncthreads();
    if (tid < 128) {
        const float ri = 1.0f / sqrtf((wsm[0] + wsm[1]) * (1.0f / 128.0f) + EPS);
        const float z = P.projs[(size_t)b * INDIM + 8192 + hv * 128 + e];
        P.ogs[(size_t)b * VALD + hv * 128 + e] = f2bf(o * ri * P.gnorm[e] * (z / (1.0f + expf(-z))));
    }
    __syncthreads();
}

__device__ __forceinline__ int t5_bucket(int d) {
    if (d < 16) return d;
    const int v = 16 + (int)(logf((float)d / 16.0f) / logf(8.0f) * 16.0f);
    return v < 31 ? v : 31;
}
struct AttnArgs { const bf16_t* Q; const bf16_t* KB; const bf16_t* VT; bf16_t* AO; const float* sinks; };
__device__ __forceinline__ void attn_unit(const AttnArgs& P, const LAS float* bias2, int b, int h, int qb, int lane) {
    asm volatile("" : "+v"(lane));
    const int n32 = lane & 31, hi = lane >> 5, kvh = h >> 3, q0 = 32 * qb;
    const float sink2 = P.sinks[h] * LOG2E;
    bf16x8 qf[4];
    const bf16_t* qp = P.Q + (size_t)(b * SEQ + q0 + n32) * D + h * 64 + 8 * hi;
#pragma unroll
    for (int s = 0; s < 4; ++s) qf[s] = *(const bf16x8*)(qp + 16 * s);
    f32x16 st[5];
    float mx = sink2;
#pragma unroll
    for (int kt = 0; kt < 5; ++kt) {
        const int j0 = q0 - 128 + 32 * kt;
#pragma unroll
        for (int r = 0; r < 16; ++r) st[kt][r] = 0.f;
        if (j0 >= 0) {
            const bf16_t* kp = P.KB + (size_t)(b * SEQ + j0 + n32) * 256 + kvh * 64 + 8 * hi;
#pragma unroll
            for (int s = 0; s < 4; ++s) { const bf16x8 kf = *(const bf16x8*)(kp + 16 * s); st[kt] = MFMA32(kf, qf[s], st[kt]); }
        }
#pragma unroll
        for (int r = 0; r < 16; ++r) {
            const int dist = 128 - 32 * kt + n32 - crow32(r, hi);
            const bool valid = (j0 >= 0) && dist >= 0 && dist < 128;
            const float sc = valid ? st[kt][r] + bias2[h * 128 + (dist & 127)] : -INFINITY;
            st[kt][r] = sc; mx = fmaxf(mx, sc);
        }
    }
    mx = fmaxf(mx, __shfl_xor(mx, 32));
    float l = 0.f;
#pragma unroll
    for (int kt = 0; kt < 5; ++kt)
#pragma unroll
        for (int r = 0; r < 16; ++r) { const float p = fast_exp2(st[kt][r] - mx); st[kt][r] = p; l += p; }
    l += __shfl_xor(l, 32);
    l += fast_exp2(sink2 - mx);
    const float linv = 1.0f / l;
    f32x16 o[2];
#pragma unroll
    for (int r = 0; r < 16; ++r) { o[0][r] = 0.f; o[1][r] = 0.f; }
#pragma unroll
    for (int kt = 0; kt < 5; ++kt) {
        const int j0 = q0 - 128 + 32 * kt;
        if (j0 >= 0) {
#pragma unroll
            for (int s2 = 0; s2 < 2; ++s2) {
                u32x4 w; w.x = pk2(st[kt][8 * s2 + 0], st[kt][8 * s2 + 1]); w.y = pk2(st[kt][8 * s2 + 2], st[kt][8 * s2 + 3]);
                w.z = pk2(st[kt][8 * s2 + 4], st[kt][8 * s2 + 5]); w.w = pk2(st[kt][8 * s2 + 6], st[kt][8 * s2 + 7]);
                const bf16x8 pa = __builtin_bit_cast(bf16x8, w);
#pragma unroll
                for (int dh = 0; dh < 2; ++dh) {
                    const bf16_t* vp = P.VT + ((size_t)(b * 4 + kvh) * 64 + 32 * dh + n32) * SEQ + j0 + 16 * s2 + 4 * hi;
                    const u32x2 lo = *(const u32x2*)vp, hi8 = *(const u32x2*)(vp + 8);
                    u32x4 vw; vw.x = lo.x; vw.y = lo.y; vw.z = hi8.x; vw.w = hi8.y;
                    o[dh] = MFMA32(pa, __builtin_bit_cast(bf16x8, vw), o[dh]);
                }
            }
        }
    }
    bf16_t* op = P.AO + (size_t)(b * SEQ + q0) * D + h * 64 + n32;
#pragma unroll
    for (int r = 0; r < 16; ++r) {
        const int m = crow32(r, hi);
        const float li = __shfl(linv, m);
        op[(size_t)m * D] = f2bf(o[0][r] * li); op[(size_t)m * D + 32] = f2bf(o[1][r] * li);
    }
}

struct SAttnArgs { const float* qs; const float* kvs; const float* ck; const float* cv; const float* sinks; bf16_t* aos; };
__device__ __forceinline__ void sattn_unit(const SAttnArgs& P, const LAS float* bias2, int b, int h, int lane) {
    const int kvh = h >> 3;
    const float qd = P.qs[(size_t)b * D + h * 64 + lane];
    const float sink2 = P.sinks[h] * LOG2E;
    float sc[2];
#pragma unroll
    for (int hh = 0; hh < 2; ++hh) {
        const int c = lane + 64 * hh + 1;
        const float* kp = (c < 128) ? P.ck + ((size_t)(b * 128 + c) * 4 + kvh) * 64 : P.kvs + (size_t)b * 512 + kvh * 64;
        float s = 0.f;
#pragma unroll
        for (int d4 = 0; d4 < 16; ++d4) { const f32x4 kv = *(const f32x4*)(kp + 4 * d4);
#pragma unroll
            for (int x = 0; x < 4; ++x) s += __uint_as_float(__builtin_amdgcn_readlane(__float_as_uint(qd), 4 * d4 + x)) * kv[x]; }
        sc[hh] = s + bias2[h * 128 + (128 - c)];
    }
    float mx = fmaxf(sc[0], sc[1]);
#pragma unroll
    for (int o = 1; o < 64; o <<= 1) mx = fmaxf(mx, __shfl_xor(mx, o));
    mx = fmaxf(mx, sink2);
    const float p0 = fast_exp2(sc[0] - mx), p1 = fast_exp2(sc[1] - mx);
    const float l = wave_sum(p0 + p1) + fast_exp2(sink2 - mx);
    float acc = 0.f;
#pragma unroll 8
    for (int cc = 0; cc < 64; ++cc) {
        const float pa = __uint_as_float(__builtin_amdgcn_readlane(__float_as_uint(p0), cc));
        const float pb = __uint_as_float(__builtin_amdgcn_readlane(__float_as_uint(p1), cc));
        const int ca = cc + 1, cb = cc + 65;
        const float* va = P.cv + ((size_t)(b * 128 + ca) * 4 + kvh) * 64;
        const float* vb = (cb < 128) ? P.cv + ((size_t)(b * 128 + cb) * 4 + kvh) * 64 : P.kvs + (size_t)b * 512 + 256 + kvh * 64;
        acc += pa * va[lane] + pb * vb[lane];
    }
    P.aos[(size_t)b * D + h * 64 + lane] = f2bf(acc / l);
}
#define XB_TMO      128
#define XB_XCNT(j)  (256  + 64 * (j))
#define XB_XSUB(j)  (1280 + 64 * (j))
#define XB_XGEN(j)  (2304 + 64 * (j))
#define XB_TOP      3328
#define XB_TOPGEN   3392
#define XCD_BAR_WORDS 3456
#define XB_SPIN_CAP (1u << 18)

__device__ __forceinline__ unsigned xb_ld(unsigned* p)              { return __hip_atomic_load(p, __ATOMIC_RELAXED, __HIP_MEMORY_SCOPE_AGENT); }
__device__ __forceinline__ unsigned xb_add(unsigned* p, unsigned v) { return __hip_atomic_fetch_add(p, v, __ATOMIC_RELAXED, __HIP_MEMORY_SCOPE_AGENT); }
__device__ __forceinline__ unsigned xb_xcc_id() { return (unsigned)__builtin_amdgcn_s_getreg((3 << 11) | 20) & 0xFu; }
#define XB_SPIN(cond, bar) do { unsigned _sp = 0; while (cond) { __builtin_amdgcn_s_sleep(1); \
    if ((++_sp & 255u) == 0u) { if (xb_ld(&(bar)[XB_TMO])) break; if (_sp > XB_SPIN_CAP) { atomicAdd(&(bar)[XB_TMO], 1u); break; } } } } while (0)

struct XcdBarrier {
    unsigned* bar; unsigned x;
    volatile LAS unsigned* st;
};

__device__ __forceinline__ XcdBarrier xcd_barrier_post(unsigned* bar, volatile LAS unsigned* st) {
    XcdBarrier b; b.bar = bar; b.x = xb_xcc_id(); b.st = st;
    if (threadIdx.x == 0) (void)xb_add(&bar[XB_XCNT(b.x)], 1u);
    return b;
}
__device__ __forceinline__ void xcd_barrier_complete(unsigned* bar, unsigned x, unsigned& nloc, unsigned& nx) {
    const unsigned G = gridDim.x * gridDim.y * gridDim.z;
    unsigned sum, cnt, mine, sp = 0u;
    for (;;) {
        sum = 0u; cnt = 0u; mine = 0u;
#pragma unroll
        for (unsigned j = 0; j < 16; ++j) { const unsigned c = xb_ld(&bar[XB_XCNT(j)]); sum += c; cnt += (c > 0u) ? 1u : 0u; mine = (j == x) ? c : mine; }
        if (sum == G) break;
        __builtin_amdgcn_s_sleep(1);
        if ((++sp & 255u) == 0u) { if (xb_ld(&bar[XB_TMO])) break; if (sp > XB_SPIN_CAP) { atomicAdd(&bar[XB_TMO], 1u); break; } }
    }
    nloc = mine > 0u ? mine : 1u; nx = cnt > 0u ? cnt : 1u;
}

__device__ __forceinline__ void xcd_barrier(const XcdBarrier& b) {
    asm volatile("s_waitcnt vmcnt(0)" ::: "memory");
    __syncthreads();
    if (threadIdx.x == 0) {
        unsigned* bar = b.bar;
        __builtin_amdgcn_s_waitcnt(0);
        unsigned nloc = b.st[0], nx = b.st[1];
        if (nloc == 0u) { xcd_barrier_complete(bar, b.x, nloc, nx); b.st[0] = nloc; b.st[1] = nx; }
        const unsigned old = xb_add(&bar[XB_XSUB(b.x)], 1u);
        const unsigned gen = old / nloc;
        if (old + 1u == (gen + 1u) * nloc) {
            __builtin_amdgcn_fence(__ATOMIC_RELEASE, "agent");
            asm volatile("s_waitcnt vmcnt(0)" ::: "memory");
            const unsigned og = xb_add(&bar[XB_TOP], 1u);
            const unsigned tg = og / nx;
            if (og + 1u == (tg + 1u) * nx) xb_add(&bar[XB_TOPGEN], 1u);
            else XB_SPIN(xb_ld(&bar[XB_TOPGEN]) == tg, bar);
            __builtin_amdgcn_fence(__ATOMIC_ACQUIRE, "agent");
            xb_add(&bar[XB_XGEN(b.x)], 1u);
            asm volatile("s_waitcnt vmcnt(0)" ::: "memory");
        } else {
            XB_SPIN(xb_ld(&bar[XB_XGEN(b.x)]) == gen, bar);
            __builtin_amdgcn_fence(__ATOMIC_ACQUIRE, "agent");
            asm volatile("s_waitcnt vmcnt(0)" ::: "memory");
        }
    }
    __syncthreads();
}

constexpr int CW_BARBASE = 131072, BAR_REGION_WORDS = 4096;
constexpr int PH_FINAL = 25, N_PHASES = 26;
#ifndef MK_EN
#define MK_EN 0xffff
#endif
#define EN(k) (((MK_EN) >> (k)) & 1)
struct Args { const float* in[23]; float* out; unsigned char* ws; int ph_lo, ph_hi, li, pad; };

constexpr size_t O_Y = 0, O_YS = 16777216, O_DP = 16842752, O_CP = 21037056, O_KP = 21233664, O_VP = 21364736, O_DS = 21495808, O_CS = 55050240, O_KS = 56623104, O_VS = 57671680;

__global__ void __launch_bounds__(NTHR, 2) mk_fwd(Args args) {
    extern __shared__ __attribute__((aligned(16))) unsigned char lds_raw[];
    LAS unsigned char* lds = (LAS unsigned char*)lds_raw;
    volatile LAS unsigned* MISC = (volatile LAS unsigned*)(lds + MISC_OFF);
    const int G = gridDim.x, bid = blockIdx.x;
    if (threadIdx.x < 64) MISC[threadIdx.x] = 0u;
    __syncthreads();
    XcdBarrier bar = xcd_barrier_post((unsigned*)(args.ws + WS_CTL) + CW_BARBASE + args.li * BAR_REGION_WORDS, MISC + 8);
    const int lo = args.ph_lo, hi = args.ph_hi;
#define IN(k) (lo <= (k) && (k) < hi)
#define SEAM(knext) do { if (IN(knext)) xcd_barrier(bar); } while (0)
typedef const float* const __attribute__((address_space(4)))* KP_T;
#define KARG(k) (kp[(k)])
#define PH_LOCALS \
    int tid = threadIdx.x; asm volatile("" : "+v"(tid)); \
    const int lane = tid & 63, wid = __builtin_amdgcn_readfirstlane(tid >> 6); \
    KP_T kp = (KP_T)__builtin_amdgcn_kernarg_segment_ptr(); asm volatile("" : "+s"(kp)); \
    unsigned char* ws = (unsigned char*)KARG(24); \
    float* out = (float*)KARG(23); \
    const int gw = bid * NWAVES + wid, NGW = G * NWAVES; \
    float* ssq = (float*)(ws + WS_SSQP); float* ssqs = (float*)(ws + WS_SSQSP); \
    LAS float* red = (LAS float*)lds; \
    (void)gw; (void)NGW; (void)lane; (void)out; (void)ssq; (void)ssqs; (void)red;
#define RINVS ((LAS float*)(lds + 131072))
#define BUILD_RINVS(site_ptr) do { if (tid < 32) { const float* p_ = (site_ptr) + tid * 64; float s_ = 0.f; for (int i_ = 0; i_ < 64; ++i_) s_ += p_[i_]; RINVS[tid] = rinv_of(s_); } __syncthreads(); } while (0)
#define ssq_in (ssq + (size_t)(2 * L) * MP * 32)
#define ssqs_in (ssqs + (2 * L) * SB * 64)
#define ssq_mid (ssq + (size_t)(2 * L + 1) * MP * 32)
#define ssqs_mid (ssqs + (2 * L + 1) * SB * 64)
#define ssq_out (ssq + (size_t)(2 * L + 2) * MP * 32)
#define ssqs_out (ssqs + (2 * L + 2) * SB * 64)
#define x_prompt (KARG(0))
#define x_sample (KARG(1))
#define state_delta (KARG(2))
#define state_conv (KARG(3))
#define cache_k (KARG(4))
#define cache_v (KARG(5))
#define norm_mix (KARG(6))
#define norm_ffn (KARG(7))
#define w_in (KARG(8))
#define conv_w (KARG(9))
#define a_log (KARG(10))
#define dt_bias (KARG(11))
#define gnorm (KARG(12))
#define w_out (KARG(13))
#define norm_kv (KARG(14))
#define w_kv (KARG(15))
#define w_q (KARG(16))
#define w_o (KARG(17))
#define sinks (KARG(18))
#define rel_bias (KARG(19))
#define w_gu (KARG(20))
#define w_dn (KARG(21))
#define norm_final (KARG(22))
#define WIN_T ((bf16_t*)(ws + WS_WIN))
#define WBA_T ((bf16_t*)(ws + WS_WBA))
#define WOUT_T ((bf16_t*)(ws + WS_WOUT))
#define WGU_T ((bf16_t*)(ws + WS_WGU))
#define WDN_T ((bf16_t*)(ws + WS_WDN))
#define WQKV_T ((bf16_t*)(ws + WS_WQKV))
#define WQ1_T ((bf16_t*)(ws + WS_WQ1))
#define WO_T ((bf16_t*)(ws + WS_WO))
#define X ((float*)(ws + WS_X))
#define XB ((bf16_t*)(ws + WS_XB))
#define PROJ ((bf16_t*)(ws + WS_PROJ))
#define BETA ((float*)(ws + WS_BETA))
#define GG ((float*)(ws + WS_G))
#define OG ((bf16_t*)(ws + WS_OG))
#define MID ((bf16_t*)(ws + WS_MID))
#define QB ((bf16_t*)(ws + WS_Q))
#define KB ((bf16_t*)(ws + WS_K))
#define VT ((bf16_t*)(ws + WS_VT))
#define AO ((bf16_t*)(ws + WS_AO))
#define XS ((float*)(ws + WS_SMP + SM_XS))
#define XSB ((bf16_t*)(ws + WS_SMP + SM_XSB))
#define PROJS ((float*)(ws + WS_SMP + SM_PROJS))
#define QKVS ((float*)(ws + WS_SMP + SM_QKVS))
#define BETAS ((float*)(ws + WS_SMP + SM_BETAS))
#define GS ((float*)(ws + WS_SMP + SM_GS))
#define OGS ((bf16_t*)(ws + WS_SMP + SM_OGS))
#define MIDS ((bf16_t*)(ws + WS_SMP + SM_MIDS))
#define QS ((float*)(ws + WS_SMP + SM_QS))
#define KVS ((float*)(ws + WS_SMP + SM_KVS))
#define AOS ((bf16_t*)(ws + WS_SMP + SM_AOS))

    if (EN(0) && IN(0)) {
        PH_LOCALS
        LAS float* scr = (LAS float*)(lds + wid * 16640);
        constexpr int I_IN = 32 * 192, I_BA = 32, I_OUT = 64 * 32, I_GU = 32 * 176, I_DN = 88 * 32, I_KV = 32 * 8, I_Q = 32 * 32;
        constexpr int NITEMS = 2 * (I_IN + I_BA) + 2 * I_OUT + 4 * I_GU + 4 * I_DN + I_KV + 2 * I_Q + 2 * I_Q;
        for (int it = gw; it < NITEMS; it += NGW) {
            int r = it;
            if (r < 2 * I_IN) { const int l = r / I_IN; r %= I_IN; const int kb = r / 192, nb = r % 192;
                tr_item(w_in + (size_t)l * D * INDIM, INDIM, 64 * nb, D, 64 * kb, WIN_T + (size_t)l * INW * D, 64 * nb, norm_mix + l * D, 1.f, scr, lane); continue; } r -= 2 * I_IN;
            if (r < 2 * I_BA) { const int l = r / I_BA; const int kb = r % I_BA;
                tr_item(w_in + (size_t)l * D * INDIM, INDIM, INW, D, 64 * kb, WBA_T + (size_t)l * 64 * D, 0, norm_mix + l * D, 1.f, scr, lane); continue; } r -= 2 * I_BA;
            if (r < 2 * I_OUT) { const int l = r / I_OUT; r %= I_OUT; const int kb = r / 32, nb = r % 32;
                tr_item(w_out + (size_t)l * VALD * D, D, 64 * nb, VALD, 64 * kb, WOUT_T + (size_t)l * D * VALD, 64 * nb, nullptr, 1.f, scr, lane); continue; } r -= 2 * I_OUT;
            if (r < 4 * I_GU) { const int l = r / I_GU; r %= I_GU; const int kb = r / 176, nb = r % 176; const int c = 64 * nb;
                const int drow = c < FF ? 256 * (c >> 7) + (c & 127) : 256 * ((c - FF) >> 7) + 128 + ((c - FF) & 127);
                tr_item(w_gu + (size_t)l * D * GU, GU, c, D, 64 * kb, WGU_T + (size_t)l * GU * D, drow, norm_ffn + l * D, 1.f, scr, lane); continue; } r -= 4 * I_GU;
            if (r < 4 * I_DN) { const int l = r / I_DN; r %= I_DN; const int kb = r / 32, nb = r % 32;
                tr_item(w_dn + (size_t)l * FF * D, D, 64 * nb, FF, 64 * kb, WDN_T + (size_t)l * D * FF, 64 * nb, nullptr, 1.f, scr, lane); continue; } r -= 4 * I_DN;
            if (r < I_KV) { const int kb = r / 8, nb = r % 8;
                tr_item(w_kv, 512, 64 * nb, D, 64 * kb, WQKV_T, 2048 + 64 * nb, norm_kv, 1.f, scr, lane); continue; } r -= I_KV;
            if (r < 2 * I_Q) { const int j = r / I_Q; r %= I_Q; const int kb = r / 32, nb = r % 32;
                tr_item(w_q + (size_t)j * D * D, D, 64 * nb, D, 64 * kb, j == 0 ? WQKV_T : WQ1_T, 64 * nb, norm_mix + (2 + j) * D, QSCALE, scr, lane); continue; } r -= 2 * I_Q;
            { const int j = r / I_Q; r %= I_Q; const int kb = r / 32, nb = r % 32;
                tr_item(w_o + (size_t)j * D * D, D, 64 * nb, D, 64 * kb, WO_T + (size_t)j * D * D, 64 * nb, nullptr, 1.f, scr, lane); }
        }
        for (int m = gw; m < MP + SB; m += NGW) {
            if (m < MP) row_to_bf16(x_prompt + (size_t)m * D, XB + (size_t)m * D, ssq + (size_t)m * 32, 32, lane);
            else row_to_bf16(x_sample + (size_t)(m - MP) * D, XSB + (size_t)(m - MP) * D, ssqs + (size_t)(m - MP) * 64, 64, lane);
        }
        for (int i = bid * NTHR + tid; i < 2 * SB * 127 * 64; i += G * NTHR) {
            const int which = i / (SB * 127 * 64), r = i % (SB * 127 * 64), b = r / (127 * 64), o = r % (127 * 64);
            const f32x4 v = *(const f32x4*)((which ? cache_v : cache_k) + (size_t)b * 128 * 256 + 256 + 4 * o);
            *(f32x4*)(out + (which ? O_VS : O_KS) + (size_t)b * 128 * 256 + 4 * o) = v;
        }
        SEAM(1);
    }

#pragma unroll 1
    for (int L = 0; L < 4; ++L) {
        const int pb = 1 + 6 * L; const bool isA = L < 2; const int j = L - 2;
        if (IN(pb)) {
            PH_LOCALS
            if (EN(1) && isA) {
                const bf16_t* Wt = WIN_T + (size_t)L * INW * D; const bf16_t* Wba = WBA_T + (size_t)L * 64 * D;
                { pg8::Gemm g{XB, Wt, MP, INW, D}; pg8::StaticOrder S; S.init(MP, INW, G, bid);
                  pg8::EpiProj E{PROJ, INW, ssq_in, 32};
                  pg8::gemm_phase<pg8::EpiProj, pg8::StaticOrder, true, true>(lds, g, S, E); }
                const float* al = a_log + L * 32; const float* dtb = dt_bias + L * 32;
                BUILD_RINVS(ssqs_in);
                for (int su = bid; su < 384 + 1 + 256; su += G) {
                    if (su < 384) {
                        skinny_unit<false>(XSB, D, Wt + (size_t)su * 32 * D, nullptr, D, D, red, wid, lane, tid,
                            [&](int m, int n, float v0, float) { PROJS[(size_t)m * INDIM + su * 32 + n] = v0 * RINVS[m]; });
                    } else if (su == 384) {
                        skinny_unit<true>(XSB, D, Wba, Wba + 32 * D, D, D, red, wid, lane, tid,
                            [&](int m, int n, float v0, float v1) { const float ri = RINVS[m]; PROJS[(size_t)m * INDIM + INW + n] = v0 * ri; PROJS[(size_t)m * INDIM + INW + 32 + n] = v1 * ri; });
                    } else {
                        const int u = su - 385;
                        skinny_unit<true>(XB + (size_t)u * 32 * D, D, Wba, Wba + 32 * D, D, D, red, wid, lane, tid,
                            [&](int m, int n, float v0, float v1) { const int row = 32 * u + m; const float ri = rinv_row_full(ssq_in, row);
                                const float braw = v0 * ri, xx = v1 * ri + dtb[n]; const float sp = xx > 20.f ? xx : log1pf(expf(xx));
                                BETA[(size_t)row * 32 + n] = 1.0f / (1.0f + expf(-braw)); GG[(size_t)row * 32 + n] = -expf(al[n]) * sp; });
                    }
                }
            } else if (EN(2) && !isA) {
                const bf16_t* Wt = j == 0 ? WQKV_T : WQ1_T; const int N = j == 0 ? 2560 : 2048;
                { pg8::Gemm g{XB, Wt, MP, N, D}; pg8::StaticOrder S; S.init(MP, N, G, bid);
                  pg8::EpiQKV E{QB, KB, VT, out + O_KP, out + O_VP, ssq_in};
                  pg8::gemm_phase<pg8::EpiQKV, pg8::StaticOrder, true, true>(lds, g, S, E); }
                BUILD_RINVS(ssqs_in);
                for (int su = bid; su < N / 32; su += G) {
                    skinny_unit<false>(XSB, D, Wt + (size_t)su * 32 * D, nullptr, D, D, red, wid, lane, tid,
                        [&](int m, int n, float v0, float) { const float v = v0 * RINVS[m]; const int c = su * 32 + n;
                            if (c < 2048) QS[(size_t)m * D + c] = v;
                            else { KVS[(size_t)m * 512 + (c - 2048)] = v;
                                   if (c < 2304) out[O_KS + ((size_t)m * 128 + 127) * 256 + (c - 2048)] = v; else out[O_VS + ((size_t)m * 128 + 127) * 256 + (c - 2304)] = v; } });
                }
            }
            SEAM(isA ? pb + 1 : pb + 2);
        }
        if (EN(3) && isA && IN(pb + 1)) {
            PH_LOCALS
            PrepArgs P{PROJ, BETA, GG, conv_w + (size_t)L * 4 * CONVD, ws + WS_PREPA, ws + WS_PREPU, (float*)(ws + WS_EGL), out + O_CP + (size_t)L * BATCH * 3 * CONVD};
            for (int u = bid; u < BATCH * 16 * NCH; u += G) { const int n = u & 31, kh = (u >> 5) & 15, b = u >> 9; prep_unit(P, lds, b, kh, n, tid, wid, lane); }
            SConvArgs SP{PROJS, state_conv + (size_t)L * SB * 3 * CONVD, conv_w + (size_t)L * 4 * CONVD, a_log + L * 32, dt_bias + L * 32, QKVS, BETAS, GS, out + O_CS + (size_t)L * SB * 3 * CONVD};
            for (int it = gw; it < SB * 64; it += NGW) sconv_item(SP, it >> 6, it & 63, lane);
            SEAM(pb + 2);
        }
        if (IN(pb + 2)) {
            PH_LOCALS
            if (EN(4) && isA) {
                ScanArgs P{ws + WS_PREPA, ws + WS_PREPU, (const float*)(ws + WS_EGL), PROJ, gnorm + L * 128, (args.pad & 4) ? MID : OG, (args.pad & 4) ? (float*)QB : out + O_DP + (size_t)L * BATCH * 32 * 128 * 128, args.pad};
                if (!(args.pad & 1)) for (int u = bid; u < BATCH * 32; u += G) scan_unit(P, lds, u >> 5, u & 31, tid, wid, lane);
                SRecArgs R{QKVS, BETAS, GS, PROJS, gnorm + L * 128, state_delta + (size_t)L * SB * 32 * 128 * 128, out + O_DS + (size_t)L * SB * 32 * 128 * 128, OGS};
                const int base = G > 128 ? 128 : 0, nb = G > 128 ? G - 128 : G;
                if (!(args.pad & 2) && bid >= base) for (int su = bid - base; su < SB * 32; su += nb) srec_unit(R, lds, su >> 5, su & 31, tid);
            } else if (EN(5) && !isA) {
                LAS float* bias2 = (LAS float*)lds;
                for (int i = tid; i < 32 * 128; i += NTHR) { const int h = i >> 7, dist = i & 127; bias2[i] = rel_bias[t5_bucket(dist) * 32 + h] * LOG2E; }
                __syncthreads();
                AttnArgs P{QB, KB, VT, AO, sinks + j * 32};
                for (int u = gw; u < BATCH * 32 * 64; u += NGW) { const int g8 = u & 7, qb = (u >> 3) & 63, kvh = (u >> 9) & 3, b = u >> 11; attn_unit(P, bias2, b, kvh * 8 + g8, qb, lane); }
                SAttnArgs SP{QS, KVS, cache_k, cache_v, sinks + j * 32, AOS};
                for (int u = gw; u < SB * 32; u += NGW) sattn_unit(SP, bias2, u >> 5, u & 31, lane);
                __syncthreads();
            }
            SEAM(pb + 3);
        }
        if (EN(6) && IN(pb + 3)) {
            PH_LOCALS
            const bf16_t* A = isA ? OG : AO; const int K = isA ? VALD : D;
            const bf16_t* Wt = isA ? WOUT_T + (size_t)L * D * VALD : WO_T + (size_t)j * D * D;
            const float* base = L == 0 ? x_prompt : X; const float* bases = L == 0 ? x_sample : XS;
            { pg8::Gemm g{A, Wt, MP, D, K}; pg8::StaticOrder S; S.init(MP, D, G, bid);
              pg8::EpiRes E{base, X, XB, ssq_mid};
              pg8::gemm_phase<pg8::EpiRes, pg8::StaticOrder, true, true>(lds, g, S, E); }
            const bf16_t* As = isA ? OGS : AOS;
            for (int su = bid; su < 64; su += G) {
                skinny_unit<false>(As, K, Wt + (size_t)su * 32 * K, nullptr, K, K, red, wid, lane, tid,
                    [&](int m, int n, float v0, float) { const size_t o = (size_t)m * D + su * 32 + n; const float v = bases[o] + v0; XS[o] = v; XSB[o] = f2bf(v);
                        float s = v * v; s += __shfl_xor(s, 1); s += __shfl_xor(s, 2); s += __shfl_xor(s, 4); s += __shfl_xor(s, 8); s += __shfl_xor(s, 16);
                        if (n == 0) ssqs_mid[m * 64 + su] = s; });
            }
            SEAM(pb + 4);
        }
        if (EN(7) && IN(pb + 4)) {
            PH_LOCALS
            const bf16_t* Wt = WGU_T + (size_t)L * GU * D;
            { pg8::Gemm g{XB, Wt, MP, GU, D}; pg8::StaticOrder S; S.init(MP, GU, G, bid);
              pg8::EpiSwiglu E{MID, ssq_mid};
              pg8::gemm_phase<pg8::EpiSwiglu, pg8::StaticOrder, true, true>(lds, g, S, E); }
            BUILD_RINVS(ssqs_mid);
            for (int su = bid; su < FF / 32; su += G) {
                const int t = su >> 2, s4 = su & 3;
                skinny_unit<true>(XSB, D, Wt + (size_t)(256 * t + 32 * s4) * D, Wt + (size_t)(256 * t + 128 + 32 * s4) * D, D, D, red, wid, lane, tid,
                    [&](int m, int n, float v0, float v1) { const float ri = RINVS[m]; const float gt = v0 * ri, up = v1 * ri;
                        MIDS[(size_t)m * FF + su * 32 + n] = f2bf(gt / (1.0f + expf(-gt)) * up); });
            }
            SEAM(pb + 5);
        }
        if (EN(8) && IN(pb + 5)) {
            PH_LOCALS
            const bf16_t* Wt = WDN_T + (size_t)L * D * FF;
            { pg8::Gemm g{MID, Wt, MP, D, FF}; pg8::StaticOrder S; S.init(MP, D, G, bid);
              pg8::EpiRes E{X, X, XB, ssq_out};
              pg8::gemm_phase<pg8::EpiRes, pg8::StaticOrder, true, true>(lds, g, S, E); }
            for (int su = bid; su < 64; su += G) {
                skinny_unit<false>(MIDS, FF, Wt + (size_t)su * 32 * FF, nullptr, FF, FF, red, wid, lane, tid,
                    [&](int m, int n, float v0, float) { const size_t o = (size_t)m * D + su * 32 + n; const float v = XS[o] + v0; XS[o] = v; XSB[o] = f2bf(v);
                        float s = v * v; s += __shfl_xor(s, 1); s += __shfl_xor(s, 2); s += __shfl_xor(s, 4); s += __shfl_xor(s, 8); s += __shfl_xor(s, 16);
                        if (n == 0) ssqs_out[m * 64 + su] = s; });
            }
            SEAM(L == 3 ? PH_FINAL : pb + 6);
        }
    }
    if (EN(9) && IN(PH_FINAL)) {
        PH_LOCALS
        const float* sq = ssq + (size_t)8 * MP * 32; const float* sqs = ssqs + 8 * SB * 64;
        for (int m = gw; m < MP + SB; m += NGW) {
            const bool sp = m >= MP; const int r = sp ? m - MP : m;
            const float ri = rinv_of(wave_sum(sp ? sqs[r * 64 + lane] : (lane < 32 ? sq[(size_t)r * 32 + lane] : 0.f)));
            const f32x4* xr = (const f32x4*)((sp ? XS : X) + (size_t)r * D) + lane; f32x4* yr = (f32x4*)(out + (sp ? O_YS : O_Y) + (size_t)r * D) + lane; const f32x4* gr = (const f32x4*)norm_final + lane;
#pragma unroll
            for (int q = 0; q < 8; ++q) yr[64 * q] = xr[64 * q] * ri * gr[64 * q];
        }
    }
#undef IN
#undef SEAM
}
#undef RINVS
#undef BUILD_RINVS
#undef x_prompt
#undef x_sample
#undef state_delta
#undef state_conv
#undef cache_k
#undef cache_v
#undef norm_mix
#undef norm_ffn
#undef w_in
#undef conv_w
#undef a_log
#undef dt_bias
#undef gnorm
#undef w_out
#undef norm_kv
#undef w_kv
#undef w_q
#undef w_o
#undef sinks
#undef rel_bias
#undef w_gu
#undef w_dn
#undef norm_final
#undef WIN_T
#undef WBA_T
#undef WOUT_T
#undef WGU_T
#undef WDN_T
#undef WQKV_T
#undef WQ1_T
#undef WO_T
#undef X
#undef XB
#undef PROJ
#undef BETA
#undef GG
#undef OG
#undef MID
#undef QB
#undef KB
#undef VT
#undef AO
#undef XS
#undef XSB
#undef PROJS
#undef QKVS
#undef BETAS
#undef GS
#undef OGS
#undef MIDS
#undef QS
#undef KVS
#undef AOS
#undef ssq_in
#undef ssqs_in
#undef ssq_mid
#undef ssqs_mid
#undef ssq_out
#undef ssqs_out
#undef PH_LOCALS
#undef KARG

#ifndef MK_PER_PHASE
#define MK_PER_PHASE 0
#endif
static int mk_grid = 0;
static bool mk_setup(int n_in, size_t ws_size) {
    if (mk_grid == 0) {
        if (n_in != 23 || ws_size < WS_END) { fprintf(stderr, "kernel_launch: unexpected inputs (%d) or workspace (%zu < %zu)\n", n_in, ws_size, (size_t)WS_END); mk_grid = -1; return false; }
        int dev = 0, cus = 0, per_cu = 0;
        if (hipGetDevice(&dev) != hipSuccess || hipDeviceGetAttribute(&cus, hipDeviceAttributeMultiprocessorCount, dev) != hipSuccess) { mk_grid = -1; return false; }
        if (hipFuncSetAttribute((const void*)mk_fwd, hipFuncAttributeMaxDynamicSharedMemorySize, LDS_BYTES) != hipSuccess) { fprintf(stderr, "kernel_launch: hipFuncSetAttribute failed\n"); mk_grid = -1; return false; }
        if (hipOccupancyMaxActiveBlocksPerMultiprocessor(&per_cu, (const void*)mk_fwd, NTHR, LDS_BYTES) != hipSuccess || per_cu < 1) { fprintf(stderr, "kernel_launch: occupancy query says %d\n", per_cu); }
        (void)hipGetLastError();
        mk_grid = cus;
    }
    return mk_grid > 0;
}
static void mk_run(void* const* d_in, void* d_out, void* d_ws, hipStream_t stream, int p_lo, int p_hi, bool per_phase, int flags = 0) {
    (void)hipMemsetAsync((char*)d_ws + WS_CTL, 0, CTL_ZERO_BYTES, stream);
    Args a{};
    for (int i = 0; i < 23; ++i) a.in[i] = (const float*)d_in[i];
    a.out = (float*)d_out; a.ws = (unsigned char*)d_ws; a.pad = flags;
    if (per_phase) {
        int li = 0;
        for (int p = p_lo; p < p_hi; ++p) {
            if (p >= 14 && p <= 24 && ((p - 1) % 6) == 1) continue;
            a.ph_lo = p; a.ph_hi = p + 1; a.li = li++;
            hipLaunchKernelGGL(mk_fwd, dim3(mk_grid), dim3(NTHR), LDS_BYTES, stream, a);
        }
    } else {
        a.ph_lo = p_lo; a.ph_hi = p_hi; a.li = 0;
        hipLaunchKernelGGL(mk_fwd, dim3(mk_grid), dim3(NTHR), LDS_BYTES, stream, a);
    }
}
#ifndef MK_NO_ENTRY
extern "C" void kernel_launch(void* const* d_in, const int* in_sizes, int n_in, void* d_out, int out_size, void* d_ws, size_t ws_size, hipStream_t stream) {
    if (!mk_setup(n_in, ws_size)) return;
    mk_run(d_in, d_out, d_ws, stream, 0, N_PHASES, MK_PER_PHASE != 0);
}
#endif
```

Before: 4.923 ms.

## Overlap weight conversion with idle GEMM blocks and pipeline skinny loads

Per-layer fp32-to-bf16 weight transposition moves into idle workgroups during earlier GEMM and recurrence phases through a new double-buffered convert_range, so conversion overlaps compute instead of running separately. The skinny MFMA loop gets explicit register double-buffering of its A/B fragments. expf, log1pf and 1/sqrtf are replaced with hardware exp2, log, rcp and rsq intrinsics. A half-M tail scheduler and HALFM GEMM variant are added, plus debug pad flags that can skip attention or redirect outputs. This adds scheduling complexity, and the fast intrinsics carry small accuracy risks.

```diff
diff --git a/kernel.hip b/kernel.hip
--- a/kernel.hip
+++ b/kernel.hip
@@ -18,23 +18,35 @@
 struct Gemm { const bf16_t* A; const bf16_t* Bt; int M, N, K; };
 
 struct StaticOrder {
-    int nM, nN, nwg, G, c;
-    __host__ __device__ void init(int M, int N, int G_, int c_) { nM = M / BM; nN = N / BM; nwg = nM * nN; G = G_; c = c_; }
+    int nM, nN, nwg, G, c, lim;
+    __host__ __device__ void init(int M, int N, int G_, int c_) { nM = M / BM; nN = N / BM; nwg = nM * nN; G = G_; c = c_; lim = nwg; }
+    __host__ __device__ void map(int L, Unit& u) const {
+        int wgid = L; { const int q = nwg / NXCD, r = nwg % NXCD, xcd = wgid % NXCD, off = wgid / NXCD; wgid = (xcd < r ? xcd * (q + 1) : r * (q + 1) + (xcd - r) * q) + off; }
+        const int nig = WGM * nN, gid = wgid / nig, fm = gid * WGM, gsz = (nM - fm) < WGM ? (nM - fm) : WGM;
+        u.pm = fm + ((wgid % nig) % gsz); u.pn = (wgid % nig) / gsz;
+    }
     __host__ __device__ bool next(int i, Unit& u) const {
-        const long L = (long)i * G + c; if (L >= nwg) return false;
-        int wgid = (int)L; { const int q = nwg / NXCD, r = nwg % NXCD, xcd = wgid % NXCD, off = wgid / NXCD; wgid = (xcd < r ? xcd * (q + 1) : r * (q + 1) + (xcd - r) * q) + off; }
-        const int nig = WGM * nN, gid = wgid / nig, fm = gid * WGM, gsz = (nM - fm) < WGM ? (nM - fm) : WGM;
-        u.pm = fm + ((wgid % nig) % gsz); u.pn = (wgid % nig) / gsz; return true;
+        const long L = (long)i * G + c; if (L >= lim) return false;
+        map((int)L, u); return true;
     }
     __device__ __forceinline__ void a_ready(const Unit&) const {}
     __device__ __forceinline__ void done(const Unit&) const {}
 };
+struct TailOrder {
+    StaticOrder base; int first;
+    __host__ __device__ bool next(int i, Unit& u) const {
+        const long t = (long)i * base.G + base.c; if (t >= 2L * (base.nwg - first)) return false;
+        Unit f; base.map(first + (int)(t >> 1), f); u.pm = 2 * f.pm + (int)(t & 1); u.pn = f.pn; return true;
+    }
+    __device__ __forceinline__ void a_ready(const Unit&) const {}
+    __device__ __forceinline__ void done(const Unit&) const {}
+};
 
 __device__ __forceinline__ unsigned cvt_pk_bf16(float lo, float hi) { unsigned r; asm volatile("v_cvt_pk_bf16_f32 %0, %1, %2" : "=v"(r) : "v"(lo), "v"(hi)); return r; }
 typedef float f32x2 __attribute__((ext_vector_type(2)));
-template <class Epi, class Sched, bool ALIGN_EPI = false, bool SP2 = false>
-__device__ __forceinline__ void gemm_phase(PG8_LAS unsigned char* lds, const Gemm g, const Sched& S, const Epi& E) {
-    int tid = threadIdx.x; asm volatile("" : "+v"(tid));
+template <class Epi, class Sched, bool ALIGN_EPI = false, bool SP2 = false, bool HALFM = false>
+__device__ __forceinline__ void gemm_phase(PG8_LAS unsigned char* lds, const Gemm g, const Sched& S, const Epi& E, int tid_in) {
+    int tid = tid_in; asm volatile("" : "+v"(tid));
     const int wid = __builtin_amdgcn_readfirstlane(tid >> 6), lane = tid & 63, wr = wid >> 2, wc = wid & 3, fr = lane & 15, fq = lane >> 4;
     const int K = g.K, nt = K / BK;
     unsigned voffA[2], voffB[2];
@@ -44,6 +56,7 @@
     const size_t kstep = (size_t)(BK * 2);
     const size_t hstep = (size_t)HALF * K * 2;
     const size_t tstep = 2 * hstep;
+    const size_t tstepA = HALFM ? hstep : tstep;
     const unsigned ldsw = (unsigned)wid * 1024u;
     const int aoff = lds_byte(wr * 64 + fr, fq * 8), boff = lds_byte(wc * 32 + fr, fq * 8);
 #define PG8_SA(b, h) (((b) * 2 + (h)) * HTB)
@@ -70,7 +83,7 @@
 #pragma unroll
                 for (int n = 0; n < 2; ++n) acc[a][b][m][n] = (f32x4){0.f, 0.f, 0.f, 0.f};
     bf16x8 At[4][2], B0[2][2], B1[2][2];
-    const char* cA = (const char*)g.A + (size_t)cur.pm * tstep; const char* cB = (const char*)g.Bt + (size_t)cur.pn * tstep;
+    const char* cA = (const char*)g.A + (size_t)cur.pm * tstepA; const char* cB = (const char*)g.Bt + (size_t)cur.pn * tstep;
     S.a_ready(cur);
     if constexpr (SP2) {
         PG8_STAGE(PG8_SB(0, 0), cB, voffB); PG8_STAGE(PG8_SB(0, 1), cB + hstep, voffB); PG8_STAGE(PG8_SA(0, 0), cA, voffA); PG8_STAGE(PG8_SA(0, 1), cA + hstep, voffA);
@@ -87,7 +100,7 @@
     }
     for (;;) {
         const bool has_next = S.next(ui + 1, nxt);
-        const char* nA = has_next ? (const char*)g.A + (size_t)nxt.pm * tstep : cA; const char* nB = has_next ? (const char*)g.Bt + (size_t)nxt.pn * tstep : cB;
+        const char* nA = has_next ? (const char*)g.A + (size_t)nxt.pm * tstepA : cA; const char* nB = has_next ? (const char*)g.Bt + (size_t)nxt.pn * tstep : cB;
         for (int t = 0; t < nt; t += 2) {
             const bool last = (t == nt - 2);
             const char* a1 = cA + (size_t)(t + 1) * kstep;
@@ -97,12 +110,12 @@
             if constexpr (SP2) {
             PG8_LDB(B0, 0, 0); PG8_LDB(B1, 0, 1); PG8_SCHED; PG8_LDA(At, 0, 0); PG8_STAGE(PG8_SA(1, 1), a1 + hstep, voffA);
             PG8_WAIT_V(8); PG8_WAIT_L(0); PG8_BAR; PG8_MMA(0, 0, At, B0); PG8_MMA(0, 1, At, B1); PG8_BAR; PG8_SCHED;
-            PG8_LDA(At, 0, 1); PG8_STAGE(PG8_SB(0, 0), b2, voffB); PG8_STAGE(PG8_SB(0, 1), b2 + hstep, voffB); PG8_STAGE(PG8_SA(0, 0), a2, voffA);
-            PG8_WAIT_V(8); PG8_WAIT_L(0); PG8_BAR; PG8_MMA(1, 0, At, B0); PG8_MMA(1, 1, At, B1); PG8_BAR; PG8_SCHED;
+            if constexpr (!HALFM) { PG8_LDA(At, 0, 1); } PG8_STAGE(PG8_SB(0, 0), b2, voffB); PG8_STAGE(PG8_SB(0, 1), b2 + hstep, voffB); PG8_STAGE(PG8_SA(0, 0), a2, voffA);
+            PG8_WAIT_V(8); PG8_WAIT_L(0); PG8_BAR; if constexpr (!HALFM) { PG8_MMA(1, 0, At, B0); PG8_MMA(1, 1, At, B1); } PG8_BAR; PG8_SCHED;
             PG8_LDB(B0, 1, 0); PG8_LDB(B1, 1, 1); PG8_SCHED; PG8_LDA(At, 1, 0); PG8_STAGE(PG8_SA(0, 1), a2 + hstep, voffA);
             PG8_WAIT_V(8); PG8_WAIT_L(0); PG8_BAR; PG8_MMA(0, 0, At, B0); PG8_MMA(0, 1, At, B1); PG8_BAR; PG8_SCHED;
-            PG8_LDA(At, 1, 1); PG8_STAGE(PG8_SB(1, 0), b3, voffB); PG8_STAGE(PG8_SB(1, 1), b3 + hstep, voffB); PG8_STAGE(PG8_SA(1, 0), a3, voffA);
-            PG8_WAIT_V(8); PG8_WAIT_L(0); PG8_BAR; PG8_MMA(1, 0, At, B0); PG8_MMA(1, 1, At, B1); PG8_BAR; PG8_SCHED;
+            if constexpr (!HALFM) { PG8_LDA(At, 1, 1); } PG8_STAGE(PG8_SB(1, 0), b3, voffB); PG8_STAGE(PG8_SB(1, 1), b3 + hstep, voffB); PG8_STAGE(PG8_SA(1, 0), a3, voffA);
+            PG8_WAIT_V(8); PG8_WAIT_L(0); PG8_BAR; if constexpr (!HALFM) { PG8_MMA(1, 0, At, B0); PG8_MMA(1, 1, At, B1); } PG8_BAR; PG8_SCHED;
             } else {
             PG8_LDB(B0, 0, 0); PG8_SCHED; PG8_LDA(At, 0, 0); PG8_STAGE(PG8_SA(1, 1), a1 + hstep, voffA);
             PG8_WAIT_L(8); PG8_BAR; PG8_WAIT_L(0); PG8_MMA(0, 0, At, B0); PG8_BAR; PG8_SCHED;
@@ -229,7 +242,11 @@
 __device__ __forceinline__ float fast_exp(float x) { return __builtin_amdgcn_exp2f(x * LOG2E); }
 __device__ __forceinline__ float fast_rcp(float x) { return __builtin_amdgcn_rcpf(x); }
 __device__ __forceinline__ float silu_f(float x) { return x * fast_rcp(1.0f + fast_exp(-x)); }
-__device__ __forceinline__ float rinv_of(float ssq) { return 1.0f / sqrtf(ssq * (1.0f / D) + EPS); }
+__device__ __forceinline__ float fast_rsq(float x) { return __builtin_amdgcn_rsqf(x); }
+__device__ __forceinline__ float fast_log2(float x) { return __builtin_amdgcn_logf(x); }
+__device__ __forceinline__ float sigmoid_f(float x) { return fast_rcp(1.0f + fast_exp(-x)); }
+__device__ __forceinline__ float softplus_f(float x) { return x > 15.f ? x : fast_log2(1.0f + fast_exp(x)) * 0.6931471805599453f; }
+__device__ __forceinline__ float rinv_of(float ssq) { return fast_rsq(ssq * (1.0f / D) + EPS); }
 __device__ __forceinline__ float wave_sum(float v) {
 #pragma unroll
     for (int o = 1; o < 64; o <<= 1) v += __shfl_xor(v, o);
@@ -290,14 +307,14 @@
                 if (fq == 0) ssq[(size_t)row * 32 + u.pn * 4 + wc] = s; }
     }
 };
-struct EpiSwiglu {
+template <bool HALFM> struct EpiSwigluT {
     static constexpr bool PERM = true, AFTER_DRAIN = false;
     bf16_t* O; const float* ssq;
     __device__ __forceinline__ void operator()(const f32x4 (&acc)[2][2][4][2], const Unit& u, int wr, int wc, int fr, int fq) const {
         asm volatile("" : "+v"(fr), "+v"(fq));
-        const int row0 = u.pm * BM + wr * 64 + fr, col0 = u.pn * HALF + wc * 32 + 8 * fq;
-#pragma unroll
-        for (int ai = 0; ai < 2; ++ai)
+        const int row0 = u.pm * (HALFM ? HALF : BM) + wr * 64 + fr, col0 = u.pn * HALF + wc * 32 + 8 * fq;
+#pragma unroll
+        for (int ai = 0; ai < (HALFM ? 1 : 2); ++ai)
 #pragma unroll
             for (int m = 0; m < 4; ++m) { const int row = row0 + ai * HALF + m * 16; const float ri = rinv_row4(ssq, row, fq); float o[8];
 #pragma unroll
@@ -308,14 +325,14 @@
                 *(u32x4*)(O + (size_t)row * FF + col0) = w; }
     }
 };
-struct EpiQKV {
+template <bool HALFM> struct EpiQKVT {
     static constexpr bool PERM = true, AFTER_DRAIN = false;
     bf16_t* Q; bf16_t* KB; bf16_t* VT; float* kwin; float* vwin; const float* ssq;
     __device__ __forceinline__ void operator()(const f32x4 (&acc)[2][2][4][2], const Unit& u, int wr, int wc, int fr, int fq) const {
         asm volatile("" : "+v"(fr), "+v"(fq));
-        const int row0 = u.pm * BM + wr * 64 + fr, cl0 = wc * 32 + 8 * fq;
-#pragma unroll
-        for (int ai = 0; ai < 2; ++ai)
+        const int row0 = u.pm * (HALFM ? HALF : BM) + wr * 64 + fr, cl0 = wc * 32 + 8 * fq;
+#pragma unroll
+        for (int ai = 0; ai < (HALFM ? 1 : 2); ++ai)
 #pragma unroll
             for (int m = 0; m < 4; ++m) { const int row = row0 + ai * HALF + m * 16; const float ri = rinv_row4(ssq, row, fq); const int b = row >> 11, t = row & 2047;
 #pragma unroll
@@ -337,15 +354,21 @@
 };
 }
 
-__device__ __forceinline__ void tr_item(const float* __restrict__ src, int ld, int col0, int K, int k0, bf16_t* __restrict__ dst, int drow0,
-                                        const float* __restrict__ gain, float scale, LAS float* scr, int lane) {
-#pragma unroll 4
+struct TrItem { const float* src; bf16_t* dst; const float* gain; int ld, col0, K, k0, drow0; float scale; };
+__device__ __forceinline__ void tr_load(const TrItem& T, f32x4 (&v)[16], float (&g)[16], int lane) {
+#pragma unroll
     for (int i = 0; i < 16; ++i) {
         const int kk = 4 * i + (lane >> 4);
-        const f32x4 v = *(const f32x4*)(src + (size_t)(k0 + kk) * ld + col0 + 4 * (lane & 15));
-        const float g = gain ? gain[k0 + kk] * scale : scale;
+        v[i] = *(const f32x4*)(T.src + (size_t)(T.k0 + kk) * T.ld + T.col0 + 4 * (lane & 15));
+        g[i] = T.gain ? T.gain[T.k0 + kk] : 1.0f;
+    }
+}
+__device__ __forceinline__ void tr_store(const TrItem& T, const f32x4 (&v)[16], const float (&g)[16], LAS float* scr, int lane) {
+#pragma unroll
+    for (int i = 0; i < 16; ++i) {
+        const int kk = 4 * i + (lane >> 4); const float gg = g[i] * T.scale;
         LAS float* p = scr + kk * 65 + 4 * (lane & 15);
-        p[0] = v[0] * g; p[1] = v[1] * g; p[2] = v[2] * g; p[3] = v[3] * g;
+        p[0] = v[i][0] * gg; p[1] = v[i][1] * gg; p[2] = v[i][2] * gg; p[3] = v[i][3] * gg;
     }
     LDS_WAIT();
 #pragma unroll
@@ -353,9 +376,58 @@
         const int idx = j * 64 + lane, n = idx >> 3, kc = idx & 7;
         const LAS float* s = scr + (8 * kc) * 65 + n;
         u32x4 o; o.x = pk2(s[0], s[65]); o.y = pk2(s[2 * 65], s[3 * 65]); o.z = pk2(s[4 * 65], s[5 * 65]); o.w = pk2(s[6 * 65], s[7 * 65]);
-        *(u32x4*)(dst + (size_t)(drow0 + n) * K + k0 + 8 * kc) = o;
+        *(u32x4*)(T.dst + (size_t)(T.drow0 + n) * T.K + T.k0 + 8 * kc) = o;
     }
     LDS_WAIT();
+}
+
+typedef const float* const __attribute__((address_space(4)))* KP_T;
+constexpr int CV_IN = 32 * 192, CV_BA = 32, CV_OUT = 64 * 32, CV_GU = 32 * 176, CV_DN = 88 * 32, CV_KV = 32 * 8, CV_Q = 32 * 32;
+constexpr int CV_A = CV_IN + CV_BA + CV_OUT + CV_GU + CV_DN;
+constexpr int CV_B0 = CV_KV + 2 * CV_Q + CV_GU + CV_DN;
+constexpr int CV_B1 = 2 * CV_Q + CV_GU + CV_DN;
+__host__ __device__ constexpr int cv_count(int lam) { return lam < 2 ? CV_A : (lam == 2 ? CV_B0 : CV_B1); }
+__device__ __forceinline__ TrItem tr_decode(KP_T kp, unsigned char* ws, int lam, int r) {
+    TrItem T; T.scale = 1.f; T.gain = nullptr;
+    const float* w_gu_ = kp[20] + (size_t)lam * D * GU; const float* w_dn_ = kp[21] + (size_t)lam * FF * D;
+    bf16_t* WGU = (bf16_t*)(ws + WS_WGU) + (size_t)lam * GU * D; bf16_t* WDN = (bf16_t*)(ws + WS_WDN) + (size_t)lam * D * FF;
+    if (lam < 2) {
+        const float* w_in_ = kp[8] + (size_t)lam * D * INDIM; const float* nm = kp[6] + lam * D;
+        if (r < CV_IN) { const int kb = r / 192, nb = r % 192;
+            T.src = w_in_; T.ld = INDIM; T.col0 = 64 * nb; T.K = D; T.k0 = 64 * kb; T.dst = (bf16_t*)(ws + WS_WIN) + (size_t)lam * INW * D; T.drow0 = 64 * nb; T.gain = nm; return T; } r -= CV_IN;
+        if (r < CV_BA) { T.src = w_in_; T.ld = INDIM; T.col0 = INW; T.K = D; T.k0 = 64 * r; T.dst = (bf16_t*)(ws + WS_WBA) + (size_t)lam * 64 * D; T.drow0 = 0; T.gain = nm; return T; } r -= CV_BA;
+        if (r < CV_OUT) { const int kb = r / 32, nb = r % 32;
+            T.src = kp[13] + (size_t)lam * VALD * D; T.ld = D; T.col0 = 64 * nb; T.K = VALD; T.k0 = 64 * kb; T.dst = (bf16_t*)(ws + WS_WOUT) + (size_t)lam * D * VALD; T.drow0 = 64 * nb; return T; } r -= CV_OUT;
+    } else {
+        const int j = lam - 2;
+        if (j == 0) { if (r < CV_KV) { const int kb = r / 8, nb = r % 8;
+            T.src = kp[15]; T.ld = 512; T.col0 = 64 * nb; T.K = D; T.k0 = 64 * kb; T.dst = (bf16_t*)(ws + WS_WQKV); T.drow0 = 2048 + 64 * nb; T.gain = kp[14]; return T; } r -= CV_KV; }
+        if (r < CV_Q) { const int kb = r / 32, nb = r % 32;
+            T.src = kp[16] + (size_t)j * D * D; T.ld = D; T.col0 = 64 * nb; T.K = D; T.k0 = 64 * kb; T.dst = (bf16_t*)(ws + (j == 0 ? WS_WQKV : WS_WQ1)); T.drow0 = 64 * nb; T.gain = kp[6] + (2 + j) * D; T.scale = QSCALE; return T; } r -= CV_Q;
+        if (r < CV_Q) { const int kb = r / 32, nb = r % 32;
+            T.src = kp[17] + (size_t)j * D * D; T.ld = D; T.col0 = 64 * nb; T.K = D; T.k0 = 64 * kb; T.dst = (bf16_t*)(ws + WS_WO) + (size_t)j * D * D; T.drow0 = 64 * nb; return T; } r -= CV_Q;
+    }
+    if (r < CV_GU) { const int kb = r / 176, nb = r % 176; const int c = 64 * nb;
+        T.src = w_gu_; T.ld = GU; T.col0 = c; T.K = D; T.k0 = 64 * kb; T.dst = WGU;
+        T.drow0 = c < FF ? 256 * (c >> 7) + (c & 127) : 256 * ((c - FF) >> 7) + 128 + ((c - FF) & 127); T.gain = kp[7] + lam * D; return T; } r -= CV_GU;
+    { const int kb = r / 32, nb = r % 32;
+        T.src = w_dn_; T.ld = D; T.col0 = 64 * nb; T.K = FF; T.k0 = 64 * kb; T.dst = WDN; T.drow0 = 64 * nb; return T; }
+}
+__device__ __forceinline__ void convert_range(KP_T kp, unsigned char* ws, int lam, int first, int count, int worker, int nworkers, LAS float* scr, int lane) {
+    f32x4 va[16], vb[16]; float ga[16], gb[16];
+    int it = worker;
+    TrItem Ta = tr_decode(kp, ws, lam, first + (it < count ? it : 0)), Tb = Ta;
+    if (it < count) tr_load(Ta, va, ga, lane);
+    for (; it < count; it += 2 * nworkers) {
+        const bool hb = it + nworkers < count;
+        if (hb) { Tb = tr_decode(kp, ws, lam, first + it + nworkers); tr_load(Tb, vb, gb, lane); }
+        __builtin_amdgcn_sched_barrier(0);
+        tr_store(Ta, va, ga, scr, lane);
+        const bool ha = it + 2 * nworkers < count;
+        if (ha) { Ta = tr_decode(kp, ws, lam, first + it + 2 * nworkers); tr_load(Ta, va, ga, lane); }
+        __builtin_amdgcn_sched_barrier(0);
+        if (hb) tr_store(Tb, vb, gb, scr, lane);
+    }
 }
 
 __device__ __forceinline__ void row_to_bf16(const float* __restrict__ xrow, bf16_t* __restrict__ orow, float* ssq_out, int npart, int lane) {
@@ -381,12 +453,19 @@
     const bf16_t* ap = A + (size_t)(lane & 31) * lda + kbeg + 8 * (lane >> 5);
     const bf16_t* bp0 = B0 + (size_t)(lane & 31) * ldb + kbeg + 8 * (lane >> 5);
     const bf16_t* bp1 = (PAIR ? B1 : B0) + (size_t)(lane & 31) * ldb + kbeg + 8 * (lane >> 5);
-#pragma unroll 4
-    for (int k = 0; k < kw; k += 16) {
-        const bf16x8 a = *(const bf16x8*)(ap + k);
-        const bf16x8 b0 = *(const bf16x8*)(bp0 + k);
-        acc0 = MFMA32(a, b0, acc0);
-        if (PAIR) { const bf16x8 b1 = *(const bf16x8*)(bp1 + k); acc1 = MFMA32(a, b1, acc1); }
+    bf16x8 fa[4], fb0[4], fb1[4], ga[4], gb0[4], gb1[4];
+#pragma unroll
+    for (int i = 0; i < 4; ++i) { fa[i] = *(const bf16x8*)(ap + 16 * i); fb0[i] = *(const bf16x8*)(bp0 + 16 * i); if (PAIR) fb1[i] = *(const bf16x8*)(bp1 + 16 * i); }
+    for (int k = 0; k < kw; k += 64) {
+        const int kn = k + 64 < kw ? k + 64 : k;
+#pragma unroll
+        for (int i = 0; i < 4; ++i) { ga[i] = *(const bf16x8*)(ap + kn + 16 * i); gb0[i] = *(const bf16x8*)(bp0 + kn + 16 * i); if (PAIR) gb1[i] = *(const bf16x8*)(bp1 + kn + 16 * i); }
+        __builtin_amdgcn_sched_barrier(0);
+#pragma unroll
+        for (int i = 0; i < 4; ++i) { acc0 = MFMA32(fa[i], fb0[i], acc0); if (PAIR) acc1 = MFMA32(fa[i], fb1[i], acc1); }
+        __builtin_amdgcn_sched_barrier(0);
+#pragma unroll
+        for (int i = 0; i < 4; ++i) { fa[i] = ga[i]; fb0[i] = gb0[i]; if (PAIR) fb1[i] = gb1[i]; }
     }
 #pragma unroll
     for (int r = 0; r < 16; ++r) { red[((wid * 2 + 0) * 16 + r) * 64 + lane] = acc0[r]; if (PAIR) red[((wid * 2 + 1) * 16 + r) * 64 + lane] = acc1[r]; }
@@ -416,64 +495,75 @@
 template <int IDX, int END> __device__ __forceinline__ void ti_prologue(const LAS float* A, f32x4 (&buf)[4][4]) {
     if constexpr (IDX < END) { ti_load<IDX>(A, buf); ti_prologue<IDX + 1, END>(A, buf); }
 }
-template <int IDX, int END, int DEPTH> __device__ __forceinline__ void ti_steps(const LAS float* A, f32x4 (&buf)[4][4], float (&t)[64], float (&acc)[4], int c) {
+typedef float f32x2v __attribute__((ext_vector_type(2)));
+template <int IDX, int END, int DEPTH> __device__ __forceinline__ void ti_steps(const LAS float* A, f32x4 (&buf)[4][4], f32x2v (&tn)[32], f32x2v (&acc)[4], int c) {
     if constexpr (IDX < END) {
         constexpr int q = ti_q(IDX), g = IDX - q * (q + 1) / 2;
         __builtin_amdgcn_sched_barrier(0);
         if constexpr (g == 0) {
 #pragma unroll
-            for (int r = 0; r < 4; ++r) acc[r] = (c == 4 * q + r) ? 1.f : 0.f;
+            for (int r = 0; r < 4; ++r) acc[r] = (f32x2v){(c == 4 * q + r) ? 1.f : 0.f, 0.f};
         }
         if constexpr (g < q) {
 #pragma unroll
-            for (int r = 0; r < 4; ++r) { const f32x4 av = buf[IDX % 4][r]; acc[r] -= (av[0] * t[4 * g] + av[1] * t[4 * g + 1]) + (av[2] * t[4 * g + 2] + av[3] * t[4 * g + 3]); }
+            for (int r = 0; r < 4; ++r) { const f32x4 av = buf[IDX % 4][r];
+                acc[r] = __builtin_elementwise_fma((f32x2v){av[0], av[1]}, tn[2 * g], acc[r]);
+                acc[r] = __builtin_elementwise_fma((f32x2v){av[2], av[3]}, tn[2 * g + 1], acc[r]); }
         } else {
             const f32x4 a1 = buf[IDX % 4][1], a2 = buf[IDX % 4][2], a3 = buf[IDX % 4][3];
-            const float t0 = acc[0];
-            const float t1 = acc[1] - a1[0] * t0;
-            const float t2 = acc[2] - (a2[0] * t0 + a2[1] * t1);
-            const float t3 = acc[3] - ((a3[0] * t0 + a3[1] * t1) + a3[2] * t2);
-            t[4 * q] = t0; t[4 * q + 1] = t1; t[4 * q + 2] = t2; t[4 * q + 3] = t3;
+            const float t0 = acc[0][0] + acc[0][1];
+            const float t1 = (acc[1][0] + acc[1][1]) - a1[0] * t0;
+            const float t2 = (acc[2][0] + acc[2][1]) - (a2[0] * t0 + a2[1] * t1);
+            const float t3 = (acc[3][0] + acc[3][1]) - ((a3[0] * t0 + a3[1] * t1) + a3[2] * t2);
+            tn[2 * q] = (f32x2v){-t0, -t1}; tn[2 * q + 1] = (f32x2v){-t2, -t3};
         }
         __builtin_amdgcn_sched_barrier(0);
         if constexpr (IDX + DEPTH < END) ti_load<IDX + DEPTH>(A, buf);
-        ti_steps<IDX + 1, END, DEPTH>(A, buf, t, acc, c);
-    }
-}
-
-struct PrepArgs { const bf16_t* proj; const float* beta; const float* g; const float* convw; unsigned char* prepa; unsigned char* prepu; float* egl; float* conv_p; };
-
+        ti_steps<IDX + 1, END, DEPTH>(A, buf, tn, acc, c);
+    }
+}
+
+struct PrepArgs { const bf16_t* proj; const float* beta; const float* g; const float* convw; unsigned char* prepa; unsigned char* prepu; float* egl; float* conv_p; int xf; };
+
+struct PrepRaw { bf16_t h0, h1, h2; bf16_t raw[64]; float c0, c1, c2, c3; float gv, bt; };
+__device__ __forceinline__ void prep_fetch(const PrepArgs& P, int b, int kh, int n, int tid, int wid, int lane, PrepRaw& R) {
+    const int r0 = b * SEQ + n * 64, t = tid;
+    const int gcol = t < 128 ? kh * 128 + t : (t < 256 ? 2048 + kh * 128 + (t - 128) : 4096 + kh * 256 + (t - 256));
+    R.c0 = P.convw[gcol]; R.c1 = P.convw[CONVD + gcol]; R.c2 = P.convw[2 * CONVD + gcol]; R.c3 = P.convw[3 * CONVD + gcol];
+    const bf16_t* pp = P.proj + (size_t)r0 * INW + gcol;
+    R.h0 = 0; R.h1 = 0; R.h2 = 0;
+    if (n > 0) { R.h0 = pp[-3 * (long)INW]; R.h1 = pp[-2 * (long)INW]; R.h2 = pp[-(long)INW]; }
+#pragma unroll
+    for (int j = 0; j < 64; ++j) R.raw[j] = pp[(size_t)j * INW];
+    R.gv = 0.f; R.bt = 0.f;
+    if (wid < 2) { const int hv = 2 * kh + wid; R.gv = P.g[(size_t)(r0 + lane) * 32 + hv]; R.bt = P.beta[(size_t)(r0 + lane) * 32 + hv]; }
+}
 __device__ __forceinline__ void prep_unit(const PrepArgs& P, LAS unsigned char* lds, int b, int kh, int n, int tid, int wid, int lane) {
     asm volatile("" : "+v"(tid), "+v"(lane));
+    PrepRaw R; prep_fetch(P, b, kh, n, tid, wid, lane, R);
     LAS bf16_t* QN = (LAS bf16_t*)(lds + PL_QN); LAS bf16_t* KN = (LAS bf16_t*)(lds + PL_KN);
     LAS bf16_t* KT = (LAS bf16_t*)(lds + PL_KT); LAS bf16_t* VTt = (LAS bf16_t*)(lds + PL_VT);
     LAS float* AM = (LAS float*)(lds + PL_AM); LAS float* TAB = (LAS float*)(lds + PL_TAB);
     const int r0 = b * SEQ + n * 64;
     if (wid < 2) {
-        const int hv = 2 * kh + wid;
-        float gv = P.g[(size_t)(r0 + lane) * 32 + hv];
+        float gv = R.gv;
 #pragma unroll
         for (int o = 1; o < 64; o <<= 1) { const float t = __shfl_up(gv, o); if (lane >= o) gv += t; }
         TAB[wid * 64 + lane] = gv;
-        TAB[128 + wid * 64 + lane] = P.beta[(size_t)(r0 + lane) * 32 + hv];
+        TAB[128 + wid * 64 + lane] = R.bt;
     }
     __syncthreads();
     {
         const int t = tid;
         const int gcol = t < 128 ? kh * 128 + t : (t < 256 ? 2048 + kh * 128 + (t - 128) : 4096 + kh * 256 + (t - 256));
-        const float c0 = P.convw[gcol], c1 = P.convw[CONVD + gcol], c2 = P.convw[2 * CONVD + gcol], c3 = P.convw[3 * CONVD + gcol];
-        const bf16_t* pp = P.proj + (size_t)r0 * INW + gcol;
-        float w0 = 0.f, w1 = 0.f, w2 = 0.f;
-        if (n > 0) { w0 = bf2f(pp[-3 * (long)INW]); w1 = bf2f(pp[-2 * (long)INW]); w2 = bf2f(pp[-(long)INW]); }
+        const float c0 = R.c0, c1 = R.c1, c2 = R.c2, c3 = R.c3;
+        float w0 = bf2f(R.h0), w1 = bf2f(R.h1), w2 = bf2f(R.h2);
         const int vh = (t - 256) >> 7;
-        bf16_t rawb[64];
-#pragma unroll
-        for (int j = 0; j < 64; ++j) rawb[j] = pp[(size_t)j * INW];
 #pragma unroll
         for (int jb = 0; jb < 8; ++jb) {
             float raw[8];
 #pragma unroll
-            for (int e = 0; e < 8; ++e) raw[e] = bf2f(rawb[jb * 8 + e]);
+            for (int e = 0; e < 8; ++e) raw[e] = bf2f(R.raw[jb * 8 + e]);
             float ov[8];
 #pragma unroll
             for (int e = 0; e < 8; ++e) { const float cv = w0 * c0 + w1 * c1 + w2 * c2 + raw[e] * c3; ov[e] = silu_f(cv); w0 = w1; w1 = w2; w2 = raw[e]; }
@@ -495,6 +585,7 @@
         }
     }
     __syncthreads();
+    if (P.xf & 512) return;
     {
         const int arr = tid >> 8, row = (tid >> 2) & 63, part = tid & 3;
         const LAS bf16_t* p = (arr ? KN : QN) + row * NAT_LD + part * 32;
@@ -504,7 +595,7 @@
 #pragma unroll
             for (int e = 0; e < 8; ++e) { const float f = bf2f((bf16_t)v[e]); s += f * f; } }
         s += __shfl_xor(s, 1); s += __shfl_xor(s, 2);
-        if (part == 0) TAB[256 + arr * 64 + row] = 1.0f / sqrtf(s + EPS);
+        if (part == 0) TAB[256 + arr * 64 + row] = fast_rsq(s + EPS);
     }
     __syncthreads();
     const int m16 = lane & 15, q4 = lane >> 4;
@@ -556,20 +647,21 @@
         }
     }
     __syncthreads();
+    if (P.xf & 1024) return;
     asm volatile("" : "+v"(lane));
     if (wid < 2) {
         const int h = wid, c = lane;
         const LAS float* A = AM + h * 64 * AM_LD;
-        float t[64];
+        f32x2v tn[32];
         constexpr int TIDEPTH = 4, NGRP = 136;
         f32x4 buf[TIDEPTH][4];
         ti_prologue<0, TIDEPTH>(A, buf);
-        float acc[4];
-        ti_steps<0, NGRP, TIDEPTH>(A, buf, t, acc, c);
+        f32x2v acc[4];
+        ti_steps<0, NGRP, TIDEPTH>(A, buf, tn, acc, c);
         const float scc = -TAB[320 + c] * TAB[128 + h * 64 + c] * fast_exp(TAB[h * 64 + c]);
         LAS bf16_t* T = (LAS bf16_t*)(lds + PL_T + h * 9216); LAS bf16_t* TP = (LAS bf16_t*)(lds + PL_TP + h * 9216);
 #pragma unroll
-        for (int i = 0; i < 64; ++i) { T[i * TR_LD + c] = f2bf(t[i]); TP[i * TR_LD + c] = f2bf(t[i] * scc); }
+        for (int i = 0; i < 64; ++i) { const float ti = -tn[i >> 1][i & 1]; T[i * TR_LD + c] = f2bf(ti); TP[i * TR_LD + c] = f2bf(ti * scc); }
     } else {
         for (int f = wid - 2; f < 32; f += 6) {
             const int h = f >> 4, mt = (f >> 1) & 7, s = f & 1, d = 16 * mt + m16;
@@ -584,6 +676,7 @@
         }
     }
     __syncthreads();
+    if (P.xf & 2048) return;
     {
         asm volatile("" : "+v"(lane)); const int m16 = lane & 15, q4 = lane >> 4;
         const int h = wid >> 2, it = wid & 3;
@@ -772,18 +865,18 @@
         const float p0 = P.sconv[((size_t)b * 3 + 0) * CONVD + c], p1 = P.sconv[((size_t)b * 3 + 1) * CONVD + c], p2 = P.sconv[((size_t)b * 3 + 2) * CONVD + c];
         const float acc = p0 * P.convw[c] + p1 * P.convw[CONVD + c] + p2 * P.convw[2 * CONVD + c] + raw * P.convw[3 * CONVD + c];
         P.conv_s[((size_t)b * 3 + 0) * CONVD + c] = p1; P.conv_s[((size_t)b * 3 + 1) * CONVD + c] = p2; P.conv_s[((size_t)b * 3 + 2) * CONVD + c] = raw;
-        v[hh] = acc / (1.0f + expf(-acc));
+        v[hh] = silu_f(acc);
     }
     if (cg < 32) {
         const float s = wave_sum(v[0] * v[0] + v[1] * v[1]);
-        float r = 1.0f / sqrtf(s + EPS); if (cg < 16) r *= 0.08838834764831845f;
+        float r = fast_rsq(s + EPS); if (cg < 16) r *= 0.08838834764831845f;
         v[0] *= r; v[1] *= r;
     }
     P.qkvs[(size_t)b * CONVD + cg * 128 + lane] = v[0]; P.qkvs[(size_t)b * CONVD + cg * 128 + lane + 64] = v[1];
     if (cg == 0 && lane < 32) {
         const float braw = P.projs[(size_t)b * INDIM + 12288 + lane], araw = P.projs[(size_t)b * INDIM + 12320 + lane];
-        const float xx = araw + P.dt_bias[lane]; const float sp = xx > 20.f ? xx : log1pf(expf(xx));
-        P.betas[b * 32 + lane] = 1.0f / (1.0f + expf(-braw)); P.gs[b * 32 + lane] = -expf(P.a_log[lane]) * sp;
+        const float xx = araw + P.dt_bias[lane];
+        P.betas[b * 32 + lane] = sigmoid_f(braw); P.gs[b * 32 + lane] = -fast_exp(P.a_log[lane]) * softplus_f(xx);
     }
 }
 
@@ -793,7 +886,7 @@
     LAS float* qs = (LAS float*)lds; LAS float* ks = qs + 128; LAS float* red = qs + 256; LAS float* wsm = qs + 768;
     const int e = tid & 127, dq = tid >> 7, hk = hv >> 1;
     if (tid < 128) qs[tid] = P.qkvs[(size_t)b * CONVD + hk * 128 + tid]; else if (tid < 256) ks[tid - 128] = P.qkvs[(size_t)b * CONVD + 2048 + hk * 128 + (tid - 128)];
-    const float ve = P.qkvs[(size_t)b * CONVD + 4096 + hv * 128 + e], beta = P.betas[b * 32 + hv], dec = expf(P.gs[b * 32 + hv]);
+    const float ve = P.qkvs[(size_t)b * CONVD + 4096 + hv * 128 + e], beta = P.betas[b * 32 + hv], dec = fast_exp(P.gs[b * 32 + hv]);
     const size_t sbase = ((size_t)(b * 32 + hv) * 128 + 32 * dq) * 128 + e;
     float S[32];
 #pragma unroll
@@ -818,47 +911,68 @@
     if (tid < 128) { const float s = wave_sum(o * o); if ((tid & 63) == 0) wsm[tid >> 6] = s; }
     __syncthreads();
     if (tid < 128) {
-        const float ri = 1.0f / sqrtf((wsm[0] + wsm[1]) * (1.0f / 128.0f) + EPS);
+        const float ri = fast_rsq((wsm[0] + wsm[1]) * (1.0f / 128.0f) + EPS);
         const float z = P.projs[(size_t)b * INDIM + 8192 + hv * 128 + e];
-        P.ogs[(size_t)b * VALD + hv * 128 + e] = f2bf(o * ri * P.gnorm[e] * (z / (1.0f + expf(-z))));
+        P.ogs[(size_t)b * VALD + hv * 128 + e] = f2bf(o * ri * P.gnorm[e] * silu_f(z));
     }
     __syncthreads();
 }
 
 __device__ __forceinline__ int t5_bucket(int d) {
     if (d < 16) return d;
-    const int v = 16 + (int)(logf((float)d / 16.0f) / logf(8.0f) * 16.0f);
+    const int v = 16 + (int)(fast_log2((float)d * 0.0625f) * (16.0f / 3.0f));
     return v < 31 ? v : 31;
 }
 struct AttnArgs { const bf16_t* Q; const bf16_t* KB; const bf16_t* VT; bf16_t* AO; const float* sinks; };
 __device__ __forceinline__ void attn_unit(const AttnArgs& P, const LAS float* bias2, int b, int h, int qb, int lane) {
     asm volatile("" : "+v"(lane));
     const int n32 = lane & 31, hi = lane >> 5, kvh = h >> 3, q0 = 32 * qb;
+    const int kt0 = q0 >= 128 ? 0 : (128 - q0) >> 5;
     const float sink2 = P.sinks[h] * LOG2E;
-    bf16x8 qf[4];
+    bf16x8 qf[4], kf[5][4];
     const bf16_t* qp = P.Q + (size_t)(b * SEQ + q0 + n32) * D + h * 64 + 8 * hi;
 #pragma unroll
     for (int s = 0; s < 4; ++s) qf[s] = *(const bf16x8*)(qp + 16 * s);
+#pragma unroll
+    for (int kt = 0; kt < 5; ++kt) {
+        const int j0 = q0 - 128 + 32 * kt, jc = j0 >= 0 ? j0 : 0;
+        const bf16_t* kp = P.KB + (size_t)(b * SEQ + jc + n32) * 256 + kvh * 64 + 8 * hi;
+#pragma unroll
+        for (int s = 0; s < 4; ++s) kf[kt][s] = *(const bf16x8*)(kp + 16 * s);
+    }
+    SCHED_FENCE();
     f32x16 st[5];
+#pragma unroll
+    for (int kt = 0; kt < 5; ++kt) {
+#pragma unroll
+        for (int r = 0; r < 16; ++r) st[kt][r] = 0.f;
+#pragma unroll
+        for (int s = 0; s < 4; ++s) st[kt] = MFMA32(kf[kt][s], qf[s], st[kt]);
+    }
+    SCHED_FENCE();
+    u32x2 vlo[5][2][2], vhi[5][2][2];
+#pragma unroll
+    for (int kt = 0; kt < 5; ++kt) {
+        const int j0 = q0 - 128 + 32 * kt, jc = j0 >= 0 ? j0 : 0;
+#pragma unroll
+        for (int s2 = 0; s2 < 2; ++s2)
+#pragma unroll
+            for (int dh = 0; dh < 2; ++dh) {
+                const bf16_t* vp = P.VT + ((size_t)(b * 4 + kvh) * 64 + 32 * dh + n32) * SEQ + jc + 16 * s2 + 4 * hi;
+                vlo[kt][s2][dh] = *(const u32x2*)vp; vhi[kt][s2][dh] = *(const u32x2*)(vp + 8);
+            }
+    }
+    SCHED_FENCE();
     float mx = sink2;
 #pragma unroll
-    for (int kt = 0; kt < 5; ++kt) {
-        const int j0 = q0 - 128 + 32 * kt;
-#pragma unroll
-        for (int r = 0; r < 16; ++r) st[kt][r] = 0.f;
-        if (j0 >= 0) {
-            const bf16_t* kp = P.KB + (size_t)(b * SEQ + j0 + n32) * 256 + kvh * 64 + 8 * hi;
-#pragma unroll
-            for (int s = 0; s < 4; ++s) { const bf16x8 kf = *(const bf16x8*)(kp + 16 * s); st[kt] = MFMA32(kf, qf[s], st[kt]); }
-        }
+    for (int kt = 0; kt < 5; ++kt)
 #pragma unroll
         for (int r = 0; r < 16; ++r) {
             const int dist = 128 - 32 * kt + n32 - crow32(r, hi);
-            const bool valid = (j0 >= 0) && dist >= 0 && dist < 128;
+            const bool valid = (kt >= kt0) && dist >= 0 && dist < 128;
             const float sc = valid ? st[kt][r] + bias2[h * 128 + (dist & 127)] : -INFINITY;
             st[kt][r] = sc; mx = fmaxf(mx, sc);
         }
-    }
     mx = fmaxf(mx, __shfl_xor(mx, 32));
     float l = 0.f;
 #pragma unroll
@@ -867,29 +981,23 @@
         for (int r = 0; r < 16; ++r) { const float p = fast_exp2(st[kt][r] - mx); st[kt][r] = p; l += p; }
     l += __shfl_xor(l, 32);
     l += fast_exp2(sink2 - mx);
-    const float linv = 1.0f / l;
+    const float linv = fast_rcp(l);
     f32x16 o[2];
 #pragma unroll
     for (int r = 0; r < 16; ++r) { o[0][r] = 0.f; o[1][r] = 0.f; }
 #pragma unroll
-    for (int kt = 0; kt < 5; ++kt) {
-        const int j0 = q0 - 128 + 32 * kt;
-        if (j0 >= 0) {
-#pragma unroll
-            for (int s2 = 0; s2 < 2; ++s2) {
-                u32x4 w; w.x = pk2(st[kt][8 * s2 + 0], st[kt][8 * s2 + 1]); w.y = pk2(st[kt][8 * s2 + 2], st[kt][8 * s2 + 3]);
-                w.z = pk2(st[kt][8 * s2 + 4], st[kt][8 * s2 + 5]); w.w = pk2(st[kt][8 * s2 + 6], st[kt][8 * s2 + 7]);
-                const bf16x8 pa = __builtin_bit_cast(bf16x8, w);
-#pragma unroll
-                for (int dh = 0; dh < 2; ++dh) {
-                    const bf16_t* vp = P.VT + ((size_t)(b * 4 + kvh) * 64 + 32 * dh + n32) * SEQ + j0 + 16 * s2 + 4 * hi;
-                    const u32x2 lo = *(const u32x2*)vp, hi8 = *(const u32x2*)(vp + 8);
-                    u32x4 vw; vw.x = lo.x; vw.y = lo.y; vw.z = hi8.x; vw.w = hi8.y;
-                    o[dh] = MFMA32(pa, __builtin_bit_cast(bf16x8, vw), o[dh]);
-                }
+    for (int kt = 0; kt < 5; ++kt)
+#pragma unroll
+        for (int s2 = 0; s2 < 2; ++s2) {
+            u32x4 w; w.x = pk2(st[kt][8 * s2 + 0], st[kt][8 * s2 + 1]); w.y = pk2(st[kt][8 * s2 + 2], st[kt][8 * s2 + 3]);
+            w.z = pk2(st[kt][8 * s2 + 4], st[kt][8 * s2 + 5]); w.w = pk2(st[kt][8 * s2 + 6], st[kt][8 * s2 + 7]);
+            const bf16x8 pa = __builtin_bit_cast(bf16x8, w);
+#pragma unroll
+            for (int dh = 0; dh < 2; ++dh) {
+                u32x4 vw; vw.x = vlo[kt][s2][dh].x; vw.y = vlo[kt][s2][dh].y; vw.z = vhi[kt][s2][dh].x; vw.w = vhi[kt][s2][dh].y;
+                o[dh] = MFMA32(pa, __builtin_bit_cast(bf16x8, vw), o[dh]);
             }
         }
-    }
     bf16_t* op = P.AO + (size_t)(b * SEQ + q0) * D + h * 64 + n32;
 #pragma unroll
     for (int r = 0; r < 16; ++r) {
@@ -973,15 +1081,16 @@
     nloc = mine > 0u ? mine : 1u; nx = cnt > 0u ? cnt : 1u;
 }
 
-__device__ __forceinline__ void xcd_barrier(const XcdBarrier& b) {
+__device__ __forceinline__ void xcd_barrier(const XcdBarrier& b, int tid_) {
     asm volatile("s_waitcnt vmcnt(0)" ::: "memory");
     __syncthreads();
-    if (threadIdx.x == 0) {
-        unsigned* bar = b.bar;
+    if (tid_ == 0) {
+        unsigned* bar = b.bar; unsigned bx = b.x;
+        asm volatile("" : "+s"(bar), "+s"(bx));
         __builtin_amdgcn_s_waitcnt(0);
         unsigned nloc = b.st[0], nx = b.st[1];
-        if (nloc == 0u) { xcd_barrier_complete(bar, b.x, nloc, nx); b.st[0] = nloc; b.st[1] = nx; }
-        const unsigned old = xb_add(&bar[XB_XSUB(b.x)], 1u);
+        if (nloc == 0u) { xcd_barrier_complete(bar, bx, nloc, nx); b.st[0] = nloc; b.st[1] = nx; }
+        const unsigned old = xb_add(&bar[XB_XSUB(bx)], 1u);
         const unsigned gen = old / nloc;
         if (old + 1u == (gen + 1u) * nloc) {
             __builtin_amdgcn_fence(__ATOMIC_RELEASE, "agent");
@@ -991,10 +1100,10 @@
             if (og + 1u == (tg + 1u) * nx) xb_add(&bar[XB_TOPGEN], 1u);
             else XB_SPIN(xb_ld(&bar[XB_TOPGEN]) == tg, bar);
             __builtin_amdgcn_fence(__ATOMIC_ACQUIRE, "agent");
-            xb_add(&bar[XB_XGEN(b.x)], 1u);
+            xb_add(&bar[XB_XGEN(bx)], 1u);
             asm volatile("s_waitcnt vmcnt(0)" ::: "memory");
         } else {
-            XB_SPIN(xb_ld(&bar[XB_XGEN(b.x)]) == gen, bar);
+            XB_SPIN(xb_ld(&bar[XB_XGEN(bx)]) == gen, bar);
             __builtin_amdgcn_fence(__ATOMIC_ACQUIRE, "agent");
             asm volatile("s_waitcnt vmcnt(0)" ::: "memory");
         }
@@ -1017,16 +1126,16 @@
     LAS unsigned char* lds = (LAS unsigned char*)lds_raw;
     volatile LAS unsigned* MISC = (volatile LAS unsigned*)(lds + MISC_OFF);
     const int G = gridDim.x, bid = blockIdx.x;
+    const int wid0 = __builtin_amdgcn_readfirstlane((int)threadIdx.x >> 6);
     if (threadIdx.x < 64) MISC[threadIdx.x] = 0u;
     __syncthreads();
     XcdBarrier bar = xcd_barrier_post((unsigned*)(args.ws + WS_CTL) + CW_BARBASE + args.li * BAR_REGION_WORDS, MISC + 8);
     const int lo = args.ph_lo, hi = args.ph_hi;
 #define IN(k) (lo <= (k) && (k) < hi)
-#define SEAM(knext) do { if (IN(knext)) xcd_barrier(bar); } while (0)
-typedef const float* const __attribute__((address_space(4)))* KP_T;
+#define SEAM(knext) do { if (IN(knext)) xcd_barrier(bar, tid); } while (0)
 #define KARG(k) (kp[(k)])
 #define PH_LOCALS \
-    int tid = threadIdx.x; asm volatile("" : "+v"(tid)); \
+    int tid; asm volatile("v_mbcnt_lo_u32_b32 %0, -1, 0\n\tv_mbcnt_hi_u32_b32 %0, -1, %0" : "=v"(tid)); tid += wid0 * 64;     \
     const int lane = tid & 63, wid = __builtin_amdgcn_readfirstlane(tid >> 6); \
     KP_T kp = (KP_T)__builtin_amdgcn_kernarg_segment_ptr(); asm volatile("" : "+s"(kp)); \
     unsigned char* ws = (unsigned char*)KARG(24); \
@@ -1035,6 +1144,7 @@
     float* ssq = (float*)(ws + WS_SSQP); float* ssqs = (float*)(ws + WS_SSQSP); \
     LAS float* red = (LAS float*)lds; \
     (void)gw; (void)NGW; (void)lane; (void)out; (void)ssq; (void)ssqs; (void)red;
+#define CV_SPLIT(lam) ((lam) == 1 ? 7900 : ((lam) == 2 ? 5100 : 5200))
 #define RINVS ((LAS float*)(lds + 131072))
 #define BUILD_RINVS(site_ptr) do { if (tid < 32) { const float* p_ = (site_ptr) + tid * 64; float s_ = 0.f; for (int i_ = 0; i_ < 64; ++i_) s_ += p_[i_]; RINVS[tid] = rinv_of(s_); } __syncthreads(); } while (0)
 #define ssq_in (ssq + (size_t)(2 * L) * MP * 32)
@@ -1100,28 +1210,7 @@
     if (EN(0) && IN(0)) {
         PH_LOCALS
         LAS float* scr = (LAS float*)(lds + wid * 16640);
-        constexpr int I_IN = 32 * 192, I_BA = 32, I_OUT = 64 * 32, I_GU = 32 * 176, I_DN = 88 * 32, I_KV = 32 * 8, I_Q = 32 * 32;
-        constexpr int NITEMS = 2 * (I_IN + I_BA) + 2 * I_OUT + 4 * I_GU + 4 * I_DN + I_KV + 2 * I_Q + 2 * I_Q;
-        for (int it = gw; it < NITEMS; it += NGW) {
-            int r = it;
-            if (r < 2 * I_IN) { const int l = r / I_IN; r %= I_IN; const int kb = r / 192, nb = r % 192;
-                tr_item(w_in + (size_t)l * D * INDIM, INDIM, 64 * nb, D, 64 * kb, WIN_T + (size_t)l * INW * D, 64 * nb, norm_mix + l * D, 1.f, scr, lane); continue; } r -= 2 * I_IN;
-            if (r < 2 * I_BA) { const int l = r / I_BA; const int kb = r % I_BA;
-                tr_item(w_in + (size_t)l * D * INDIM, INDIM, INW, D, 64 * kb, WBA_T + (size_t)l * 64 * D, 0, norm_mix + l * D, 1.f, scr, lane); continue; } r -= 2 * I_BA;
-            if (r < 2 * I_OUT) { const int l = r / I_OUT; r %= I_OUT; const int kb = r / 32, nb = r % 32;
-                tr_item(w_out + (size_t)l * VALD * D, D, 64 * nb, VALD, 64 * kb, WOUT_T + (size_t)l * D * VALD, 64 * nb, nullptr, 1.f, scr, lane); continue; } r -= 2 * I_OUT;
-            if (r < 4 * I_GU) { const int l = r / I_GU; r %= I_GU; const int kb = r / 176, nb = r % 176; const int c = 64 * nb;
-                const int drow = c < FF ? 256 * (c >> 7) + (c & 127) : 256 * ((c - FF) >> 7) + 128 + ((c - FF) & 127);
-                tr_item(w_gu + (size_t)l * D * GU, GU, c, D, 64 * kb, WGU_T + (size_t)l * GU * D, drow, norm_ffn + l * D, 1.f, scr, lane); continue; } r -= 4 * I_GU;
-            if (r < 4 * I_DN) { const int l = r / I_DN; r %= I_DN; const int kb = r / 32, nb = r % 32;
-                tr_item(w_dn + (size_t)l * FF * D, D, 64 * nb, FF, 64 * kb, WDN_T + (size_t)l * D * FF, 64 * nb, nullptr, 1.f, scr, lane); continue; } r -= 4 * I_DN;
-            if (r < I_KV) { const int kb = r / 8, nb = r % 8;
-                tr_item(w_kv, 512, 64 * nb, D, 64 * kb, WQKV_T, 2048 + 64 * nb, norm_kv, 1.f, scr, lane); continue; } r -= I_KV;
-            if (r < 2 * I_Q) { const int j = r / I_Q; r %= I_Q; const int kb = r / 32, nb = r % 32;
-                tr_item(w_q + (size_t)j * D * D, D, 64 * nb, D, 64 * kb, j == 0 ? WQKV_T : WQ1_T, 64 * nb, norm_mix + (2 + j) * D, QSCALE, scr, lane); continue; } r -= 2 * I_Q;
-            { const int j = r / I_Q; r %= I_Q; const int kb = r / 32, nb = r % 32;
-                tr_item(w_o + (size_t)j * D * D, D, 64 * nb, D, 64 * kb, WO_T + (size_t)j * D * D, 64 * nb, nullptr, 1.f, scr, lane); }
-        }
+        convert_range(kp, ws, 0, 0, cv_count(0), gw, NGW, scr, lane);
         for (int m = gw; m < MP + SB; m += NGW) {
             if (m < MP) row_to_bf16(x_prompt + (size_t)m * D, XB + (size_t)m * D, ssq + (size_t)m * 32, 32, lane);
             else row_to_bf16(x_sample + (size_t)(m - MP) * D, XSB + (size_t)(m - MP) * D, ssqs + (size_t)(m - MP) * 64, 64, lane);
@@ -1137,13 +1226,14 @@
 #pragma unroll 1
     for (int L = 0; L < 4; ++L) {
         const int pb = 1 + 6 * L; const bool isA = L < 2; const int j = L - 2;
+        int lo = args.ph_lo, hi = args.ph_hi; asm volatile("" : "+s"(lo), "+s"(hi));
         if (IN(pb)) {
             PH_LOCALS
             if (EN(1) && isA) {
                 const bf16_t* Wt = WIN_T + (size_t)L * INW * D; const bf16_t* Wba = WBA_T + (size_t)L * 64 * D;
                 { pg8::Gemm g{XB, Wt, MP, INW, D}; pg8::StaticOrder S; S.init(MP, INW, G, bid);
                   pg8::EpiProj E{PROJ, INW, ssq_in, 32};
-                  pg8::gemm_phase<pg8::EpiProj, pg8::StaticOrder, true, true>(lds, g, S, E); }
+                  pg8::gemm_phase<pg8::EpiProj, pg8::StaticOrder, true, true>(lds, g, S, E, tid); }
                 const float* al = a_log + L * 32; const float* dtb = dt_bias + L * 32;
                 BUILD_RINVS(ssqs_in);
                 for (int su = bid; su < 384 + 1 + 256; su += G) {
@@ -1157,15 +1247,15 @@
                         const int u = su - 385;
                         skinny_unit<true>(XB + (size_t)u * 32 * D, D, Wba, Wba + 32 * D, D, D, red, wid, lane, tid,
                             [&](int m, int n, float v0, float v1) { const int row = 32 * u + m; const float ri = rinv_row_full(ssq_in, row);
-                                const float braw = v0 * ri, xx = v1 * ri + dtb[n]; const float sp = xx > 20.f ? xx : log1pf(expf(xx));
-                                BETA[(size_t)row * 32 + n] = 1.0f / (1.0f + expf(-braw)); GG[(size_t)row * 32 + n] = -expf(al[n]) * sp; });
+                                const float braw = v0 * ri, xx = v1 * ri + dtb[n];
+                                BETA[(size_t)row * 32 + n] = sigmoid_f(braw); GG[(size_t)row * 32 + n] = -fast_exp(al[n]) * softplus_f(xx); });
                     }
                 }
             } else if (EN(2) && !isA) {
                 const bf16_t* Wt = j == 0 ? WQKV_T : WQ1_T; const int N = j == 0 ? 2560 : 2048;
                 { pg8::Gemm g{XB, Wt, MP, N, D}; pg8::StaticOrder S; S.init(MP, N, G, bid);
-                  pg8::EpiQKV E{QB, KB, VT, out + O_KP, out + O_VP, ssq_in};
-                  pg8::gemm_phase<pg8::EpiQKV, pg8::StaticOrder, true, true>(lds, g, S, E); }
+                  pg8::EpiQKVT<false> E{QB, KB, VT, out + O_KP, out + O_VP, ssq_in};
+                  pg8::gemm_phase<pg8::EpiQKVT<false>, pg8::StaticOrder, true, true>(lds, g, S, E, tid); }
                 BUILD_RINVS(ssqs_in);
                 for (int su = bid; su < N / 32; su += G) {
                     skinny_unit<false>(XSB, D, Wt + (size_t)su * 32 * D, nullptr, D, D, red, wid, lane, tid,
@@ -1174,12 +1264,19 @@
                             else { KVS[(size_t)m * 512 + (c - 2048)] = v;
                                    if (c < 2304) out[O_KS + ((size_t)m * 128 + 127) * 256 + (c - 2048)] = v; else out[O_VS + ((size_t)m * 128 + 127) * 256 + (c - 2304)] = v; } });
                 }
+                if (j == 0) {
+                    const int nwg_ = (MP / 256) * (N / 256), rounds = (nwg_ + G - 1) / G, nidle = rounds * G - nwg_;
+                    if (nidle > 0 && bid >= G - nidle) {
+                        __syncthreads();
+                        convert_range(kp, ws, 3, 0, CV_SPLIT(3), (bid - (G - nidle)) * NWAVES + wid, nidle * NWAVES, (LAS float*)(lds + wid * 16640), lane);
+                    }
+                }
             }
             SEAM(isA ? pb + 1 : pb + 2);
         }
         if (EN(3) && isA && IN(pb + 1)) {
             PH_LOCALS
-            PrepArgs P{PROJ, BETA, GG, conv_w + (size_t)L * 4 * CONVD, ws + WS_PREPA, ws + WS_PREPU, (float*)(ws + WS_EGL), out + O_CP + (size_t)L * BATCH * 3 * CONVD};
+            PrepArgs P{PROJ, BETA, GG, conv_w + (size_t)L * 4 * CONVD, ws + WS_PREPA, ws + WS_PREPU, (float*)(ws + WS_EGL), out + O_CP + (size_t)L * BATCH * 3 * CONVD, args.pad};
             for (int u = bid; u < BATCH * 16 * NCH; u += G) { const int n = u & 31, kh = (u >> 5) & 15, b = u >> 9; prep_unit(P, lds, b, kh, n, tid, wid, lane); }
             SConvArgs SP{PROJS, state_conv + (size_t)L * SB * 3 * CONVD, conv_w + (size_t)L * 4 * CONVD, a_log + L * 32, dt_bias + L * 32, QKVS, BETAS, GS, out + O_CS + (size_t)L * SB * 3 * CONVD};
             for (int it = gw; it < SB * 64; it += NGW) sconv_item(SP, it >> 6, it & 63, lane);
@@ -1193,14 +1290,18 @@
                 SRecArgs R{QKVS, BETAS, GS, PROJS, gnorm + L * 128, state_delta + (size_t)L * SB * 32 * 128 * 128, out + O_DS + (size_t)L * SB * 32 * 128 * 128, OGS};
                 const int base = G > 128 ? 128 : 0, nb = G > 128 ? G - 128 : G;
                 if (!(args.pad & 2) && bid >= base) for (int su = bid - base; su < SB * 32; su += nb) srec_unit(R, lds, su >> 5, su & 31, tid);
+                if (G > 128 && bid >= 128) {
+                    __syncthreads();
+                    convert_range(kp, ws, L + 1, 0, CV_SPLIT(L + 1), (bid - 128) * NWAVES + wid, (G - 128) * NWAVES, (LAS float*)(lds + wid * 16640), lane);
+                }
             } else if (EN(5) && !isA) {
                 LAS float* bias2 = (LAS float*)lds;
                 for (int i = tid; i < 32 * 128; i += NTHR) { const int h = i >> 7, dist = i & 127; bias2[i] = rel_bias[t5_bucket(dist) * 32 + h] * LOG2E; }
                 __syncthreads();
                 AttnArgs P{QB, KB, VT, AO, sinks + j * 32};
-                for (int u = gw; u < BATCH * 32 * 64; u += NGW) { const int g8 = u & 7, qb = (u >> 3) & 63, kvh = (u >> 9) & 3, b = u >> 11; attn_unit(P, bias2, b, kvh * 8 + g8, qb, lane); }
+                if (!(args.pad & 64)) for (int u = gw; u < BATCH * 32 * 64; u += NGW) { const int g8 = u & 7, qb = (u >> 3) & 63, kvh = (u >> 9) & 3, b = u >> 11; attn_unit(P, bias2, b, kvh * 8 + g8, qb, lane); }
                 SAttnArgs SP{QS, KVS, cache_k, cache_v, sinks + j * 32, AOS};
-                for (int u = gw; u < SB * 32; u += NGW) sattn_unit(SP, bias2, u >> 5, u & 31, lane);
+                if (!(args.pad & 32)) for (int u = gw; u < SB * 32; u += NGW) sattn_unit(SP, bias2, u >> 5, u & 31, lane);
                 __syncthreads();
             }
             SEAM(pb + 3);
@@ -1212,7 +1313,7 @@
             const float* base = L == 0 ? x_prompt : X; const float* bases = L == 0 ? x_sample : XS;
             { pg8::Gemm g{A, Wt, MP, D, K}; pg8::StaticOrder S; S.init(MP, D, G, bid);
               pg8::EpiRes E{base, X, XB, ssq_mid};
-              pg8::gemm_phase<pg8::EpiRes, pg8::StaticOrder, true, true>(lds, g, S, E); }
+              pg8::gemm_phase<pg8::EpiRes, pg8::StaticOrder, true, true>(lds, g, S, E, tid); }
             const bf16_t* As = isA ? OGS : AOS;
             for (int su = bid; su < 64; su += G) {
                 skinny_unit<false>(As, K, Wt + (size_t)su * 32 * K, nullptr, K, K, red, wid, lane, tid,
@@ -1226,14 +1327,22 @@
             PH_LOCALS
             const bf16_t* Wt = WGU_T + (size_t)L * GU * D;
             { pg8::Gemm g{XB, Wt, MP, GU, D}; pg8::StaticOrder S; S.init(MP, GU, G, bid);
-              pg8::EpiSwiglu E{MID, ssq_mid};
-              pg8::gemm_phase<pg8::EpiSwiglu, pg8::StaticOrder, true, true>(lds, g, S, E); }
+              pg8::EpiSwigluT<false> E{MID, ssq_mid};
+              pg8::gemm_phase<pg8::EpiSwigluT<false>, pg8::StaticOrder, true, true>(lds, g, S, E, tid); }
             BUILD_RINVS(ssqs_mid);
             for (int su = bid; su < FF / 32; su += G) {
                 const int t = su >> 2, s4 = su & 3;
                 skinny_unit<true>(XSB, D, Wt + (size_t)(256 * t + 32 * s4) * D, Wt + (size_t)(256 * t + 128 + 32 * s4) * D, D, D, red, wid, lane, tid,
                     [&](int m, int n, float v0, float v1) { const float ri = RINVS[m]; const float gt = v0 * ri, up = v1 * ri;
-                        MIDS[(size_t)m * FF + su * 32 + n] = f2bf(gt / (1.0f + expf(-gt)) * up); });
+                        MIDS[(size_t)m * FF + su * 32 + n] = f2bf(silu_f(gt) * up); });
+            }
+            if (L < 3) {
+                const int nwg_ = (MP / 256) * (GU / 256), rounds = (nwg_ + G - 1) / G, nidle = rounds * G - nwg_;
+                if (nidle > 0 && bid >= G - nidle) {
+                    __syncthreads();
+                    const int f0 = CV_SPLIT(L + 1);
+                    convert_range(kp, ws, L + 1, f0, cv_count(L + 1) - f0, (bid - (G - nidle)) * NWAVES + wid, nidle * NWAVES, (LAS float*)(lds + wid * 16640), lane);
+                }
             }
             SEAM(pb + 5);
         }
@@ -1241,8 +1350,9 @@
             PH_LOCALS
             const bf16_t* Wt = WDN_T + (size_t)L * D * FF;
             { pg8::Gemm g{MID, Wt, MP, D, FF}; pg8::StaticOrder S; S.init(MP, D, G, bid);
-              pg8::EpiRes E{X, X, XB, ssq_out};
-              pg8::gemm_phase<pg8::EpiRes, pg8::StaticOrder, true, true>(lds, g, S, E); }
+              const bool dm = (args.pad & 128) != 0;
+              pg8::EpiRes E{X, dm ? (float*)PROJ : X, dm ? (bf16_t*)((char*)PROJ + 64 * MiB) : XB, dm ? (float*)((char*)PROJ + 100 * MiB) : ssq_out};
+              pg8::gemm_phase<pg8::EpiRes, pg8::StaticOrder, true, true>(lds, g, S, E, tid); }
             for (int su = bid; su < 64; su += G) {
                 skinny_unit<false>(MIDS, FF, Wt + (size_t)su * 32 * FF, nullptr, FF, FF, red, wid, lane, tid,
                     [&](int m, int n, float v0, float) { const size_t o = (size_t)m * D + su * 32 + n; const float v = XS[o] + v0; XS[o] = v; XSB[o] = f2bf(v);
@@ -1267,6 +1377,7 @@
 #undef SEAM
 }
 #undef RINVS
+#undef CV_SPLIT
 #undef BUILD_RINVS
 #undef x_prompt
 #undef x_sample
```

Result: faster. 4.724 ms (-4.1%).
